# Kernel optimization log

Hardware: AMD Instinct MI355X
Metric: run time of the kernel (lower is better)

## Reference

```python
"""Hybrid streaming-encoder residual block (Hymba-style parallel head groups).

One trunk layer (DEPTH = 1) followed by a final RMSNorm:
  h   = RMSNorm(x)
  P   = h @ w_in     single combined projection whose columns are partitioned into
                     [sb_q | sb_k | sb_v | ret_q | ret_k | ret_v | ret_gate]
  A   = stick-breaking attention on group 1 (16 heads x 128), strictly causal, no positions
  R   = chunkwise-recurrent multi-scale retention on group 2 (8 heads x 256), rotary q/k,
        per-head GroupNorm, swish output gate
  x   = x + concat(RMSNorm_g(A), R) @ w_out
  x   = x + relu(RMSNorm(x) @ w_up)^2 @ w_down
  out = RMSNorm(x)
Inputs: x (BATCH, SEQ, D_MODEL) float32 plus per-layer parameters stacked on a leading
DEPTH axis. Output: (BATCH, SEQ, D_MODEL).
"""
import jax, jax.numpy as jnp
from jax import lax

D_MODEL = 4096
BATCH = 2
SEQ = 8192
DEPTH = 1

CHUNK = 64
Q_BLOCK = 128
SB_HEADS = 16
SB_HEAD_DIM = 128
SB_WIDTH = SB_HEADS * SB_HEAD_DIM
RET_HEADS = 8
RET_HEAD_DIM = 256
RET_WIDTH = RET_HEADS * RET_HEAD_DIM
MIX_WIDTH = SB_WIDTH + RET_WIDTH
IN_WIDTH = 3 * SB_WIDTH + 4 * RET_WIDTH
D_FF = 4 * D_MODEL
ROPE_BASE = 10000.0
EPS = 1e-6


def rms_norm(x, g):
    xf = x.astype(jnp.float32)
    y = xf * lax.rsqrt(jnp.mean(xf * xf, axis=-1, keepdims=True) + EPS)
    return (y * g.astype(jnp.float32)).astype(x.dtype)


def to_heads(t, n_heads):
    b, s, w = t.shape
    return t.reshape(b, s, n_heads, w // n_heads).transpose(0, 2, 1, 3)


def from_heads(t):
    b, h, s, d = t.shape
    return t.transpose(0, 2, 1, 3).reshape(b, s, h * d)


def stick_breaking_attention(q, k, v):
    """q, k, v: (B, H, S, Dh). A[t,s] = beta[t,s] * prod_{s<j<t} (1 - beta[t,j]), s < t."""
    b, h, s, dh = q.shape
    scale = dh ** -0.5
    outs = []
    for start in range(0, s, Q_BLOCK):
        end = start + Q_BLOCK
        qb = q[:, :, start:end]
        kp = k[:, :, :end]
        vp = v[:, :, :end]
        z = jnp.einsum('bhqd,bhkd->bhqk', qb, kp).astype(jnp.float32) * scale
        t_pos = start + jnp.arange(Q_BLOCK)[:, None]
        s_pos = jnp.arange(end)[None, :]
        mask = s_pos < t_pos
        log_beta = jax.nn.log_sigmoid(z)
        log_one_minus = jnp.where(mask, log_beta - z, 0.0)
        tail = lax.cumsum(log_one_minus, axis=3, reverse=True) - log_one_minus
        a = jnp.where(mask, jnp.exp(log_beta + tail), 0.0)
        outs.append(jnp.einsum('bhqk,bhkd->bhqd', a.astype(vp.dtype), vp))
    return jnp.concatenate(outs, axis=2)


def rotary(x, pos):
    """x: (B, H, S, D) float32, pos: (S,) int32 absolute positions."""
    half = x.shape[-1] // 2
    inv_freq = ROPE_BASE ** (-jnp.arange(half, dtype=jnp.float32) / half)
    ang = pos.astype(jnp.float32)[:, None] * inv_freq[None, :]
    cos, sin = jnp.cos(ang), jnp.sin(ang)
    x1, x2 = x[..., :half], x[..., half:]
    return jnp.concatenate([x1 * cos - x2 * sin, x2 * cos + x1 * sin], axis=-1)


def retention_chunkwise(q, k, v):
    """Multi-scale retention, chunkwise-recurrent form. q, k: (B,H,S,Dk), v: (B,H,S,Dv), float32."""
    b, h, s, dk = q.shape
    dv = v.shape[-1]
    n = s // CHUNK
    log_gamma = jnp.log1p(-(2.0 ** (-5.0 - jnp.arange(h, dtype=jnp.float32))))
    idx = jnp.arange(CHUNK, dtype=jnp.float32)
    rel = idx[:, None] - idx[None, :]
    decay_mask = jnp.where(rel >= 0.0,
                           jnp.exp(log_gamma[:, None, None] * jnp.maximum(rel, 0.0)), 0.0)
    q_decay = jnp.exp(log_gamma[:, None] * (idx + 1.0))
    k_decay = jnp.exp(log_gamma[:, None] * (CHUNK - 1.0 - idx))
    chunk_decay = jnp.exp(log_gamma * CHUNK)

    qc = q.reshape(b, h, n, CHUNK, dk)
    kc = k.reshape(b, h, n, CHUNK, dk)
    vc = v.reshape(b, h, n, CHUNK, dv)
    scores = jnp.einsum('bhncd,bhnmd->bhncm', qc, kc) * decay_mask[None, :, None]
    inner = jnp.einsum('bhncm,bhnme->bhnce', scores, vc)

    def step(state, xs):
        q_i, k_i, v_i = xs
        cross = jnp.einsum('bhcd,bhde->bhce', q_i, state) * q_decay[None, :, :, None]
        state = state * chunk_decay[None, :, None, None] + jnp.einsum(
            'bhcd,bhce->bhde', k_i * k_decay[None, :, :, None], v_i)
        return state, cross

    xs = (jnp.moveaxis(qc, 2, 0), jnp.moveaxis(kc, 2, 0), jnp.moveaxis(vc, 2, 0))
    state0 = jnp.zeros((b, h, dk, dv), jnp.float32)
    _, cross = lax.scan(step, state0, xs)
    cross = jnp.moveaxis(cross, 0, 2)
    return (inner + cross).reshape(b, h, s, dv)


def head_group_norm(y, g):
    """Per-head layer normalisation of (B,H,S,D), then flatten heads and apply gain."""
    mu = jnp.mean(y, axis=-1, keepdims=True)
    yc = y - mu
    yn = yc * lax.rsqrt(jnp.mean(yc * yc, axis=-1, keepdims=True) + EPS)
    return from_heads(yn) * g.astype(jnp.float32)


def setup_inputs(seed: int = 0) -> dict:
    key = jax.random.key(seed)
    ks = jax.random.split(key, 10)
    f32 = jnp.float32

    def gain(k, n):
        return 1.0 + 0.02 * jax.random.normal(k, (DEPTH, n), f32)

    return {
        "x": jax.random.normal(ks[0], (BATCH, SEQ, D_MODEL), f32),
        "attn_norm_g": gain(ks[1], D_MODEL),
        "w_in": jax.random.normal(ks[2], (DEPTH, D_MODEL, IN_WIDTH), f32) * D_MODEL ** -0.5,
        "sb_norm_g": gain(ks[3], SB_WIDTH),
        "ret_norm_g": gain(ks[4], RET_WIDTH),
        "w_out": jax.random.normal(ks[5], (DEPTH, MIX_WIDTH, D_MODEL), f32) * MIX_WIDTH ** -0.5,
        "mlp_norm_g": gain(ks[6], D_MODEL),
        "w_up": jax.random.normal(ks[7], (DEPTH, D_MODEL, D_FF), f32) * D_MODEL ** -0.5,
        "w_down": jax.random.normal(ks[8], (DEPTH, D_FF, D_MODEL), f32) * D_FF ** -0.5,
        "final_norm_g": 1.0 + 0.02 * jax.random.normal(ks[9], (D_MODEL,), f32),
    }


def reference(x, attn_norm_g, w_in, sb_norm_g, ret_norm_g, w_out, mlp_norm_g, w_up, w_down,
              final_norm_g):
    s = x.shape[1]
    pos = jnp.arange(s, dtype=jnp.int32)
    for l in range(DEPTH):
        h = rms_norm(x, attn_norm_g[l])
        proj = h @ w_in[l]
        o = 0
        sb_q = proj[..., o:o + SB_WIDTH]; o += SB_WIDTH
        sb_k = proj[..., o:o + SB_WIDTH]; o += SB_WIDTH
        sb_v = proj[..., o:o + SB_WIDTH]; o += SB_WIDTH
        r_q = proj[..., o:o + RET_WIDTH]; o += RET_WIDTH
        r_k = proj[..., o:o + RET_WIDTH]; o += RET_WIDTH
        r_v = proj[..., o:o + RET_WIDTH]; o += RET_WIDTH
        r_g = proj[..., o:o + RET_WIDTH]

        sb = stick_breaking_attention(to_heads(sb_q, SB_HEADS), to_heads(sb_k, SB_HEADS),
                                      to_heads(sb_v, SB_HEADS))
        sb = rms_norm(from_heads(sb), sb_norm_g[l])

        rq = rotary(to_heads(r_q, RET_HEADS).astype(jnp.float32), pos)
        rk = rotary(to_heads(r_k, RET_HEADS).astype(jnp.float32), pos) * RET_HEAD_DIM ** -0.5
        rv = to_heads(r_v, RET_HEADS).astype(jnp.float32)
        ret = head_group_norm(retention_chunkwise(rq, rk, rv), ret_norm_g[l])
        ret = (jax.nn.silu(r_g.astype(jnp.float32)) * ret).astype(x.dtype)

        mixed = jnp.concatenate([sb.astype(x.dtype), ret], axis=-1)
        x = x + mixed @ w_out[l]

        h2 = rms_norm(x, mlp_norm_g[l])
        x = x + jnp.square(jax.nn.relu(h2 @ w_up[l])) @ w_down[l]
    return rms_norm(x, final_norm_g)
```

## Files before the change

### kernel.hip

```cpp
#include <hip/hip_runtime.h>
#include <cstdio>
#include <cstdint>

namespace pg8 {
#define PG8_LAS __attribute__((address_space(3)))
typedef unsigned short bf16_t;
typedef short bf16x8 __attribute__((ext_vector_type(8)));
typedef float f32x4 __attribute__((ext_vector_type(4)));
typedef unsigned u32x4 __attribute__((ext_vector_type(4)));
constexpr int BM = 256, BK = 64, HALF = 128, HTB = HALF * BK * 2, STAGE_BYTES = 8 * HTB, NXCD = 8, WGM = 8;

__host__ __device__ __forceinline__ int lds_byte(int r, int c) { const int st = (r >> 4) * 2 + (c >> 5), rr = r & 15, cc = c & 31, ob = rr * 64 + cc * 2; return st * 1024 + (ob ^ (((ob >> 9) & 1) << 5)); }
__host__ __device__ __forceinline__ void stage_rc(int b, int& R, int& C) { const int st = b / 1024, sb = b % 1024, swz = sb ^ (((sb >> 9) & 1) << 5); R = (st >> 1) * 16 + swz / 64; C = (st & 1) * 32 + (swz % 64) / 2; }
__host__ __device__ __forceinline__ int perm32(int rho) { const int n = rho >> 4, i = rho & 15; return 8 * (i >> 2) + 4 * n + (i & 3); }

struct Unit { int pm, pn; };
struct Gemm { const bf16_t* A; const bf16_t* Bt; int M, N, K; };

struct StaticOrder {
    int nM, nN, nwg, G, c;
    __host__ __device__ void init(int M, int N, int G_, int c_) { nM = M / BM; nN = N / BM; nwg = nM * nN; G = G_; c = c_; }
    __host__ __device__ bool next(int i, Unit& u) const {
        const long L = (long)i * G + c; if (L >= nwg) return false;
        int wgid = (int)L; { const int q = nwg / NXCD, r = nwg % NXCD, xcd = wgid % NXCD, off = wgid / NXCD; wgid = (xcd < r ? xcd * (q + 1) : r * (q + 1) + (xcd - r) * q) + off; }
        const int nig = WGM * nN, gid = wgid / nig, fm = gid * WGM, gsz = (nM - fm) < WGM ? (nM - fm) : WGM;
        u.pm = fm + ((wgid % nig) % gsz); u.pn = (wgid % nig) / gsz; return true;
    }
    __device__ __forceinline__ void a_ready(const Unit&) const {}
    __device__ __forceinline__ void done(const Unit&) const {}
};

__device__ __forceinline__ unsigned cvt_pk_bf16(float lo, float hi) { unsigned r; asm volatile("v_cvt_pk_bf16_f32 %0, %1, %2" : "=v"(r) : "v"(lo), "v"(hi)); return r; }

template <class Epi, class Sched, bool ALIGN_EPI = false, bool SP2 = false>
__device__ __forceinline__ void gemm_phase(PG8_LAS unsigned char* lds, const Gemm g, const Sched& S, const Epi& E) {
    const int tid = threadIdx.x, wid = __builtin_amdgcn_readfirstlane(tid >> 6), lane = tid & 63, wr = wid >> 2, wc = wid & 3, fr = lane & 15, fq = lane >> 4;
    const int K = g.K, nt = K / BK;
    unsigned voffA[2], voffB[2];
#pragma unroll
    for (int i = 0; i < 2; ++i) { int R, C; stage_rc(tid * 16 + i * 8192, R, C); const int Rb = Epi::PERM ? ((R & ~31) + perm32(R & 31)) : R;
        voffA[i] = (unsigned)(R * K + C) * 2u; voffB[i] = (unsigned)(Rb * K + C) * 2u; }
    const size_t kstep = (size_t)(BK * 2);
    const size_t hstep = (size_t)HALF * K * 2;
    const size_t tstep = 2 * hstep;
    const unsigned ldsw = (unsigned)wid * 1024u;
    const int aoff = lds_byte(wr * 64 + fr, fq * 8), boff = lds_byte(wc * 32 + fr, fq * 8);
#define PG8_SA(b, h) (((b) * 2 + (h)) * HTB)
#define PG8_SB(b, h) ((4 + (b) * 2 + (h)) * HTB)
#define PG8_STAGE(bufoff, gbase, voff) do { _Pragma("unroll") for (int _i = 0; _i < 2; ++_i) \
        __builtin_amdgcn_global_load_lds((const unsigned*)((const char*)(gbase) + (voff)[_i]), (PG8_LAS unsigned*)(lds + (bufoff) + ldsw + _i * 8192), 16, 0, 0); } while (0)
#define PG8_LDA(dst, b, h) do { _Pragma("unroll") for (int m = 0; m < 4; ++m) _Pragma("unroll") for (int k = 0; k < 2; ++k) dst[m][k] = *(const PG8_LAS bf16x8*)(lds + PG8_SA(b, h) + aoff + m * 2048 + k * 1024); } while (0)
#define PG8_LDB(dst, b, h) do { _Pragma("unroll") for (int n = 0; n < 2; ++n) _Pragma("unroll") for (int k = 0; k < 2; ++k) dst[n][k] = *(const PG8_LAS bf16x8*)(lds + PG8_SB(b, h) + boff + n * 2048 + k * 1024); } while (0)
#define PG8_MMA(ai, bj, At, Bt) do { __builtin_amdgcn_s_setprio(1); _Pragma("unroll") for (int m = 0; m < 4; ++m) _Pragma("unroll") for (int n = 0; n < 2; ++n) _Pragma("unroll") for (int k = 0; k < 2; ++k) \
        acc[ai][bj][m][n] = __builtin_amdgcn_mfma_f32_16x16x32_bf16(Bt[n][k], At[m][k], acc[ai][bj][m][n], 0, 0, 0); __builtin_amdgcn_s_setprio(0); } while (0)
#define PG8_WAIT_V(n) asm volatile("s_waitcnt vmcnt(" #n ")" ::: "memory")
#define PG8_WAIT_L(n) asm volatile("s_waitcnt lgkmcnt(" #n ")" ::: "memory")
#define PG8_BAR __builtin_amdgcn_s_barrier()
#define PG8_SCHED __builtin_amdgcn_sched_barrier(0)
    Unit cur, nxt; int ui = 0;
    if (!S.next(0, cur)) return;
    f32x4 acc[2][2][4][2];
#pragma unroll
    for (int a = 0; a < 2; ++a)
#pragma unroll
        for (int b = 0; b < 2; ++b)
#pragma unroll
            for (int m = 0; m < 4; ++m)
#pragma unroll
                for (int n = 0; n < 2; ++n) acc[a][b][m][n] = (f32x4){0.f, 0.f, 0.f, 0.f};
    bf16x8 At[4][2], B0[2][2], B1[2][2];
    const char* cA = (const char*)g.A + (size_t)cur.pm * tstep; const char* cB = (const char*)g.Bt + (size_t)cur.pn * tstep;
    S.a_ready(cur);
    if constexpr (SP2) {
        PG8_STAGE(PG8_SB(0, 0), cB, voffB); PG8_STAGE(PG8_SB(0, 1), cB + hstep, voffB); PG8_STAGE(PG8_SA(0, 0), cA, voffA); PG8_STAGE(PG8_SA(0, 1), cA + hstep, voffA);
        if (wr == 1) PG8_BAR;
        PG8_WAIT_V(2); PG8_BAR;
        PG8_STAGE(PG8_SB(1, 0), cB + kstep, voffB); PG8_STAGE(PG8_SA(1, 0), cA + kstep, voffA); PG8_STAGE(PG8_SB(1, 1), cB + hstep + kstep, voffB);
        PG8_WAIT_V(6); PG8_BAR;
    } else {
        PG8_STAGE(PG8_SB(0, 0), cB, voffB); PG8_STAGE(PG8_SA(0, 0), cA, voffA); PG8_STAGE(PG8_SB(0, 1), cB + hstep, voffB); PG8_STAGE(PG8_SA(0, 1), cA + hstep, voffA);
        if (wr == 1) PG8_BAR;
        PG8_WAIT_V(4); PG8_BAR;
        PG8_STAGE(PG8_SB(1, 0), cB + kstep, voffB); PG8_STAGE(PG8_SA(1, 0), cA + kstep, voffA); PG8_STAGE(PG8_SB(1, 1), cB + hstep + kstep, voffB);
        PG8_WAIT_V(6); PG8_BAR;
    }
    for (;;) {
        const bool has_next = S.next(ui + 1, nxt);
        const char* nA = has_next ? (const char*)g.A + (size_t)nxt.pm * tstep : cA; const char* nB = has_next ? (const char*)g.Bt + (size_t)nxt.pn * tstep : cB;
        for (int t = 0; t < nt; t += 2) {
            const bool last = (t == nt - 2);
            const char* a1 = cA + (size_t)(t + 1) * kstep;
            const char* a2 = last ? nA : cA + (size_t)(t + 2) * kstep; const char* b2 = last ? nB : cB + (size_t)(t + 2) * kstep;
            const char* a3 = a2 + kstep; const char* b3 = b2 + kstep;
            if (last && has_next) S.a_ready(nxt);
            if constexpr (SP2) {
            PG8_LDB(B0, 0, 0); PG8_LDB(B1, 0, 1); PG8_SCHED; PG8_LDA(At, 0, 0); PG8_STAGE(PG8_SA(1, 1), a1 + hstep, voffA);
            PG8_WAIT_V(8); PG8_WAIT_L(0); PG8_BAR; PG8_MMA(0, 0, At, B0); PG8_MMA(0, 1, At, B1); PG8_BAR; PG8_SCHED;
            PG8_LDA(At, 0, 1); PG8_STAGE(PG8_SB(0, 0), b2, voffB); PG8_STAGE(PG8_SB(0, 1), b2 + hstep, voffB); PG8_STAGE(PG8_SA(0, 0), a2, voffA);
            PG8_WAIT_V(8); PG8_WAIT_L(0); PG8_BAR; PG8_MMA(1, 0, At, B0); PG8_MMA(1, 1, At, B1); PG8_BAR; PG8_SCHED;
            PG8_LDB(B0, 1, 0); PG8_LDB(B1, 1, 1); PG8_SCHED; PG8_LDA(At, 1, 0); PG8_STAGE(PG8_SA(0, 1), a2 + hstep, voffA);
            PG8_WAIT_V(8); PG8_WAIT_L(0); PG8_BAR; PG8_MMA(0, 0, At, B0); PG8_MMA(0, 1, At, B1); PG8_BAR; PG8_SCHED;
            PG8_LDA(At, 1, 1); PG8_STAGE(PG8_SB(1, 0), b3, voffB); PG8_STAGE(PG8_SB(1, 1), b3 + hstep, voffB); PG8_STAGE(PG8_SA(1, 0), a3, voffA);
            PG8_WAIT_V(8); PG8_WAIT_L(0); PG8_BAR; PG8_MMA(1, 0, At, B0); PG8_MMA(1, 1, At, B1); PG8_BAR; PG8_SCHED;
            } else {
            PG8_LDB(B0, 0, 0); PG8_SCHED; PG8_LDA(At, 0, 0); PG8_STAGE(PG8_SA(1, 1), a1 + hstep, voffA);
            PG8_WAIT_L(8); PG8_BAR; PG8_WAIT_L(0); PG8_MMA(0, 0, At, B0); PG8_BAR; PG8_SCHED;
            PG8_LDB(B1, 0, 1); PG8_STAGE(PG8_SB(0, 0), b2, voffB);
            PG8_BAR; PG8_WAIT_L(0); PG8_MMA(0, 1, At, B1); PG8_BAR;
            PG8_LDA(At, 0, 1); PG8_STAGE(PG8_SA(0, 0), a2, voffA);
            PG8_BAR; PG8_WAIT_L(0); PG8_MMA(1, 0, At, B0); PG8_BAR; PG8_SCHED;
            PG8_STAGE(PG8_SB(0, 1), b2 + hstep, voffB);
            PG8_WAIT_V(6); PG8_BAR; PG8_MMA(1, 1, At, B1); PG8_BAR;
            PG8_LDB(B0, 1, 0); PG8_SCHED; PG8_LDA(At, 1, 0); PG8_STAGE(PG8_SA(0, 1), a2 + hstep, voffA);
            PG8_WAIT_L(8); PG8_BAR; PG8_WAIT_L(0); PG8_MMA(0, 0, At, B0); PG8_BAR; PG8_SCHED;
            PG8_LDB(B1, 1, 1); PG8_STAGE(PG8_SB(1, 0), b3, voffB);
            PG8_BAR; PG8_WAIT_L(0); PG8_MMA(0, 1, At, B1); PG8_BAR;
            PG8_LDA(At, 1, 1); PG8_STAGE(PG8_SA(1, 0), a3, voffA);
            PG8_BAR; PG8_WAIT_L(0); PG8_MMA(1, 0, At, B0); PG8_BAR; PG8_SCHED;
            PG8_STAGE(PG8_SB(1, 1), b3 + hstep, voffB);
            PG8_WAIT_V(6); PG8_BAR; PG8_MMA(1, 1, At, B1); PG8_BAR;
            }
        }
        if constexpr (ALIGN_EPI) { if (wr == 0) PG8_BAR; }
        E(acc, cur, wr, wc, fr, fq); S.done(cur);
        if (!has_next) break;
#pragma unroll
        for (int a = 0; a < 2; ++a)
#pragma unroll
            for (int b = 0; b < 2; ++b)
#pragma unroll
                for (int m = 0; m < 4; ++m)
#pragma unroll
                    for (int n = 0; n < 2; ++n) acc[a][b][m][n] = (f32x4){0.f, 0.f, 0.f, 0.f};
        cur = nxt; cA = nA; cB = nB; ++ui;
        if constexpr (ALIGN_EPI) { if (wr == 1) PG8_BAR; }
    }
    PG8_WAIT_V(0);
    if constexpr (!ALIGN_EPI) { if (wr == 0) PG8_BAR; }
    PG8_BAR;
#undef PG8_SA
#undef PG8_SB
#undef PG8_STAGE
#undef PG8_LDA
#undef PG8_LDB
#undef PG8_MMA
#undef PG8_WAIT_V
#undef PG8_WAIT_L
#undef PG8_BAR
#undef PG8_SCHED
}
}

constexpr int NWAVES = 8;
#ifndef MK_N_LAUNCHES
#define MK_N_LAUNCHES 1
#endif
constexpr int PER_PHASE = 11;
constexpr int N_LAUNCHES = MK_N_LAUNCHES;

constexpr int BATCH = 2, T = 8192, D = 4096, M = BATCH * T;
constexpr int SBH = 16, SBD = 128, RH = 8, RD = 256;
constexpr int NIN = 14336, FF = 16384;
constexpr int C_SBQ = 0, C_SBK = 2048, C_SBV = 4096, C_RQ = 6144, C_RK = 8192, C_RV = 10240, C_RG = 12288;
constexpr float EPS = 1e-6f;
constexpr float QSCALE = 0.12751743082459868f;

constexpr size_t MiB = 1u << 20;
constexpr size_t WS_CTL = 0, CTL_ZERO_BYTES = 1 * MiB;
constexpr size_t WS_XN = 1 * MiB;
constexpr size_t WS_WIN = 129 * MiB;
constexpr size_t WS_WOUT = 241 * MiB;
constexpr size_t WS_PROJ = 273 * MiB;
constexpr size_t WS_MIX = 721 * MiB;
constexpr size_t WS_ROPE = 849 * MiB;
constexpr size_t WS_STATE = 857 * MiB;
constexpr size_t WS_WUP = 129 * MiB;
constexpr size_t WS_HID = 273 * MiB;
constexpr size_t WS_WDOWN = 785 * MiB;
constexpr size_t WS_END = 921 * MiB;
constexpr int CW_TMO = 0, CW_CODE = 1, CW_BAR = 4096;

constexpr int RING_OFF = 0, RING_BYTES = 135168;
constexpr int LDSCTL_OFF = RING_BYTES, MISC_OFF = LDSCTL_OFF + 320;
constexpr int LDS_BYTES = 147456;

#define GAS __attribute__((address_space(1)))
#define LAS __attribute__((address_space(3)))
typedef unsigned short bf16;
typedef unsigned v4u __attribute__((ext_vector_type(4)));
typedef unsigned v2u __attribute__((ext_vector_type(2)));
typedef float f32x4 __attribute__((ext_vector_type(4)));
typedef GAS unsigned gu32;
#define RLX_AGENT __ATOMIC_RELAXED, __HIP_MEMORY_SCOPE_AGENT
#define LDS_WAIT() asm volatile("s_waitcnt lgkmcnt(0)" ::: "memory")
#define VM_WAIT() asm volatile("s_waitcnt vmcnt(0)" ::: "memory")
__device__ __forceinline__ unsigned f2bf(float f) { unsigned u = __builtin_bit_cast(unsigned, f); return (u + 0x7fffu + ((u >> 16) & 1u)) >> 16; }
__device__ __forceinline__ unsigned pk2(float lo, float hi) { return f2bf(lo) | (f2bf(hi) << 16); }
__device__ __forceinline__ float bf_lo(unsigned w) { return __builtin_bit_cast(float, w << 16); }
__device__ __forceinline__ float bf_hi(unsigned w) { return __builtin_bit_cast(float, w & 0xffff0000u); }

#define XB_TMO      128
#define XB_XCNT(j)  (256  + 64 * (j))
#define XB_XSUB(j)  (1280 + 64 * (j))
#define XB_XGEN(j)  (2304 + 64 * (j))
#define XB_TOP      3328
#define XB_TOPGEN   3392
#define XCD_BAR_WORDS 3456
#define XB_SPIN_CAP (1u << 18)

__device__ __forceinline__ unsigned xb_ld(unsigned* p)              { return __hip_atomic_load(p, __ATOMIC_RELAXED, __HIP_MEMORY_SCOPE_AGENT); }
__device__ __forceinline__ unsigned xb_add(unsigned* p, unsigned v) { return __hip_atomic_fetch_add(p, v, __ATOMIC_RELAXED, __HIP_MEMORY_SCOPE_AGENT); }
__device__ __forceinline__ unsigned xb_xcc_id() { return (unsigned)__builtin_amdgcn_s_getreg((3 << 11) | 20) & 0xFu; }
#define XB_SPIN(cond, bar) do { unsigned _sp = 0; while (cond) { __builtin_amdgcn_s_sleep(1); \
    if ((++_sp & 255u) == 0u) { if (xb_ld(&(bar)[XB_TMO])) break; if (_sp > XB_SPIN_CAP) { atomicAdd(&(bar)[XB_TMO], 1u); break; } } } } while (0)

struct XcdBarrier {
    unsigned* bar; unsigned x;
    volatile LAS unsigned* st;
};
__device__ __forceinline__ XcdBarrier xcd_barrier_post(unsigned* bar, volatile LAS unsigned* st) {
    XcdBarrier b; b.bar = bar; b.x = xb_xcc_id(); b.st = st;
    if (threadIdx.x == 0) (void)xb_add(&bar[XB_XCNT(b.x)], 1u);
    return b;
}
__device__ __forceinline__ void xcd_barrier_complete(unsigned* bar, unsigned x, unsigned& nloc, unsigned& nx) {
    const unsigned G = gridDim.x * gridDim.y * gridDim.z;
    unsigned sum, cnt, mine, sp = 0u;
    for (;;) {
        sum = 0u; cnt = 0u; mine = 0u;
#pragma unroll
        for (unsigned j = 0; j < 16; ++j) { const unsigned c = xb_ld(&bar[XB_XCNT(j)]); sum += c; cnt += (c > 0u) ? 1u : 0u; mine = (j == x) ? c : mine; }
        if (sum == G) break;
        __builtin_amdgcn_s_sleep(1);
        if ((++sp & 255u) == 0u) { if (xb_ld(&bar[XB_TMO])) break; if (sp > XB_SPIN_CAP) { atomicAdd(&bar[XB_TMO], 1u); break; } }
    }
    nloc = mine > 0u ? mine : 1u; nx = cnt > 0u ? cnt : 1u;
}
__device__ __forceinline__ void xcd_barrier(const XcdBarrier& b) {
    asm volatile("s_waitcnt vmcnt(0)" ::: "memory");
    __syncthreads();
    if (threadIdx.x == 0) {
        unsigned* bar = b.bar;
        __builtin_amdgcn_s_waitcnt(0);
        unsigned nloc = b.st[0], nx = b.st[1];
        if (nloc == 0u) { xcd_barrier_complete(bar, b.x, nloc, nx); b.st[0] = nloc; b.st[1] = nx; }
        const unsigned old = xb_add(&bar[XB_XSUB(b.x)], 1u);
        const unsigned gen = old / nloc;
        if (old + 1u == (gen + 1u) * nloc) {
            __builtin_amdgcn_fence(__ATOMIC_RELEASE, "agent");
            asm volatile("s_waitcnt vmcnt(0)" ::: "memory");
            const unsigned og = xb_add(&bar[XB_TOP], 1u);
            const unsigned tg = og / nx;
            if (og + 1u == (tg + 1u) * nx) xb_add(&bar[XB_TOPGEN], 1u);
            else XB_SPIN(xb_ld(&bar[XB_TOPGEN]) == tg, bar);
            __builtin_amdgcn_fence(__ATOMIC_ACQUIRE, "agent");
            xb_add(&bar[XB_XGEN(b.x)], 1u);
            asm volatile("s_waitcnt vmcnt(0)" ::: "memory");
        } else {
            XB_SPIN(xb_ld(&bar[XB_XGEN(b.x)]) == gen, bar);
            __builtin_amdgcn_fence(__ATOMIC_ACQUIRE, "agent");
            asm volatile("s_waitcnt vmcnt(0)" ::: "memory");
        }
    }
    __syncthreads();
}

struct Frame {
    LAS unsigned char* lds;
    volatile LAS unsigned* MISC;
    gu32* ctl;
    int tid, lane, wave;
    int vcu, G;
    const float* x; float* out;
    const float *g_attn, *w_in, *g_sb, *g_ret, *w_out, *g_mlp, *w_up, *w_down, *g_fin;
    bf16 *XN, *WIN, *WOUT, *PROJ, *MIX, *WUP, *HID, *WDOWN;
    float *SBO, *ROPE, *UT; bf16* ST;
};

__device__ __forceinline__ float wave_sum(float v) {
#pragma unroll
    for (int o = 1; o < 64; o <<= 1) v += __shfl_xor(v, o);
    return v;
}
__device__ __forceinline__ void p0_transpose_item(const float* W, int K, int N, bf16* WT, LAS float* scr, int item, int lane) {
    const int nblk = N / 32, kb = item / nblk, nb = item % nblk, k0 = 64 * kb, n0 = 32 * nb;
#pragma unroll 8
    for (int i = 0; i < 32; ++i) { const int kk = 2 * i + (lane >> 5); scr[kk * 33 + (lane & 31)] = W[(size_t)(k0 + kk) * N + n0 + (lane & 31)]; }
    LDS_WAIT(); asm volatile("" ::: "memory");
    const int c = lane & 7;
#pragma unroll
    for (int j = 0; j < 4; ++j) { const int n = (lane >> 3) + 8 * j; const LAS float* s = scr + (8 * c) * 33 + n;
        v4u o; o.x = pk2(s[0 * 33], s[1 * 33]); o.y = pk2(s[2 * 33], s[3 * 33]); o.z = pk2(s[4 * 33], s[5 * 33]); o.w = pk2(s[6 * 33], s[7 * 33]);
        *(GAS v4u*)(WT + (size_t)(n0 + n) * K + k0 + 8 * c) = o; }
    LDS_WAIT(); asm volatile("" ::: "memory");
}
__device__ __forceinline__ void transpose_matrix(Frame& F, const float* W, int K, int N, bf16* WT) {
    LAS float* scr = (LAS float*)(F.lds + RING_OFF + F.wave * 16384);
    const int gw = F.vcu * NWAVES + F.wave, NGW = F.G * NWAVES;
    const int nitems = (K / 64) * (N / 32);
    for (int it = gw; it < nitems; it += NGW) p0_transpose_item(W, K, N, WT, scr, it, F.lane);
}
template <int NJ, bool OUT_BF16>
__device__ __forceinline__ void rms_row(const float* xrow, const float* g, void* orow, int lane) {
    const GAS f32x4* xr = (const GAS f32x4*)xrow + lane;
    f32x4 v[NJ]; float s = 0.f;
#pragma unroll
    for (int j = 0; j < NJ; ++j) { v[j] = xr[64 * j]; s += (v[j].x * v[j].x + v[j].y * v[j].y) + (v[j].z * v[j].z + v[j].w * v[j].w); }
    const float rstd = 1.0f / sqrtf(wave_sum(s) * (1.f / (256.f * NJ)) + EPS);
    const GAS f32x4* gr = (const GAS f32x4*)g + lane;
#pragma unroll
    for (int j = 0; j < NJ; ++j) { const f32x4 gg = gr[64 * j]; const f32x4 y = v[j] * rstd * gg;
        if constexpr (OUT_BF16) { v2u o; o.x = pk2(y.x, y.y); o.y = pk2(y.z, y.w); ((GAS v2u*)orow)[lane + 64 * j] = o; }
        else ((GAS f32x4*)orow)[lane + 64 * j] = y; }
}

__constant__ float c_log2g[8] = { -0.04580368961312479f, -0.02272007650008353f, -0.011315313227834146f, -0.005646563141142063f,
                                  -0.0028205190623786626f, -0.0014095702546713536f, -0.0007046129765893727f, -0.0003522634716290214f };
struct EpiProj {
    static constexpr bool PERM = true, AFTER_DRAIN = false;
    bf16* O; const float* rope;
    __device__ __forceinline__ void operator()(const pg8::f32x4 (&acc)[2][2][4][2], const pg8::Unit& u, int wr, int wc, int fr, int fq) const {
        const int kind = u.pn >> 3;
        const int row0 = u.pm * 256 + wr * 64 + fr, col0 = u.pn * 256 + wc * 32 + 8 * fq;
        if (kind == 3 || kind == 4) {
            const float L = c_log2g[u.pn & 7] * (kind == 3 ? 1.f : -1.f), mul = (kind == 3) ? 1.f : 0.0625f;
            const int i0 = wc * 32 + 8 * fq;
#pragma unroll
            for (int ai = 0; ai < 2; ++ai)
#pragma unroll
                for (int m = 0; m < 4; ++m) {
                    const int row = row0 + ai * 128 + m * 16, pos = row & (T - 1), tl = row & 255;
                    const float sc = __builtin_amdgcn_exp2f((float)(tl + 1) * L) * mul;
                    const float* cp = rope + (size_t)pos * 128 + i0; const float* sp = cp + (size_t)T * 128;
                    const f32x4 c0 = *(const f32x4*)cp, c1 = *(const f32x4*)(cp + 4), s0 = *(const f32x4*)sp, s1 = *(const f32x4*)(sp + 4);
                    const f32x4 a0 = acc[ai][0][m][0], a1 = acc[ai][0][m][1], b0 = acc[ai][1][m][0], b1 = acc[ai][1][m][1];
                    const f32x4 y0 = (a0 * c0 - b0 * s0) * sc, y1 = (a1 * c1 - b1 * s1) * sc, z0 = (b0 * c0 + a0 * s0) * sc, z1 = (b1 * c1 + a1 * s1) * sc;
                    bf16* rowp = O + (size_t)row * NIN + col0;
                    v4u w; w.x = pg8::cvt_pk_bf16(y0[0], y0[1]); w.y = pg8::cvt_pk_bf16(y0[2], y0[3]); w.z = pg8::cvt_pk_bf16(y1[0], y1[1]); w.w = pg8::cvt_pk_bf16(y1[2], y1[3]);
                    *(v4u*)rowp = w;
                    v4u w2; w2.x = pg8::cvt_pk_bf16(z0[0], z0[1]); w2.y = pg8::cvt_pk_bf16(z0[2], z0[3]); w2.z = pg8::cvt_pk_bf16(z1[0], z1[1]); w2.w = pg8::cvt_pk_bf16(z1[2], z1[3]);
                    *(v4u*)(rowp + 128) = w2;
                }
        } else {
            const float sc = (kind == 0) ? QSCALE : 1.f;
#pragma unroll
            for (int ai = 0; ai < 2; ++ai)
#pragma unroll
                for (int m = 0; m < 4; ++m) { bf16* rowp = O + (size_t)(row0 + ai * 128 + m * 16) * NIN + col0;
#pragma unroll
                    for (int bj = 0; bj < 2; ++bj) { f32x4 v0 = acc[ai][bj][m][0] * sc, v1 = acc[ai][bj][m][1] * sc;
                        if (kind == 6) {
#pragma unroll
                            for (int j = 0; j < 4; ++j) { v0[j] = v0[j] * __builtin_amdgcn_rcpf(1.f + __builtin_amdgcn_exp2f(-1.4426950408889634f * v0[j]));
                                                          v1[j] = v1[j] * __builtin_amdgcn_rcpf(1.f + __builtin_amdgcn_exp2f(-1.4426950408889634f * v1[j])); } }
                        v4u w; w.x = pg8::cvt_pk_bf16(v0[0], v0[1]); w.y = pg8::cvt_pk_bf16(v0[2], v0[3]); w.z = pg8::cvt_pk_bf16(v1[0], v1[1]); w.w = pg8::cvt_pk_bf16(v1[2], v1[3]);
                        *(v4u*)(rowp + bj * 128) = w; } }
        }
    }
};
struct EpiResF32 {
    static constexpr bool PERM = false, AFTER_DRAIN = false;
    const float* base; float* out; int ldc;
    __device__ __forceinline__ void operator()(const pg8::f32x4 (&acc)[2][2][4][2], const pg8::Unit& u, int wr, int wc, int fr, int fq) const {
        const int row0 = u.pm * 256 + wr * 64 + fr, col0 = u.pn * 256 + wc * 32 + 4 * fq;
#pragma unroll
        for (int ai = 0; ai < 2; ++ai)
#pragma unroll
            for (int m = 0; m < 4; ++m) { const size_t off = (size_t)(row0 + ai * 128 + m * 16) * ldc + col0;
#pragma unroll
                for (int bj = 0; bj < 2; ++bj)
#pragma unroll
                    for (int n = 0; n < 2; ++n) { const f32x4 b = *(const f32x4*)(base + off + bj * 128 + n * 16); *(f32x4*)(out + off + bj * 128 + n * 16) = b + acc[ai][bj][m][n]; } }
    }
};
struct EpiRelu2 {
    static constexpr bool PERM = true, AFTER_DRAIN = false;
    bf16* O; int ldc;
    __device__ __forceinline__ void operator()(const pg8::f32x4 (&acc)[2][2][4][2], const pg8::Unit& u, int wr, int wc, int fr, int fq) const {
        const int row0 = u.pm * 256 + wr * 64 + fr, col0 = u.pn * 256 + wc * 32 + 8 * fq;
#pragma unroll
        for (int ai = 0; ai < 2; ++ai)
#pragma unroll
            for (int m = 0; m < 4; ++m) { bf16* rowp = O + (size_t)(row0 + ai * 128 + m * 16) * ldc + col0;
#pragma unroll
                for (int bj = 0; bj < 2; ++bj) { f32x4 v0 = acc[ai][bj][m][0], v1 = acc[ai][bj][m][1];
#pragma unroll
                    for (int j = 0; j < 4; ++j) { const float a = fmaxf(v0[j], 0.f), b = fmaxf(v1[j], 0.f); v0[j] = a * a; v1[j] = b * b; }
                    v4u w; w.x = pg8::cvt_pk_bf16(v0[0], v0[1]); w.y = pg8::cvt_pk_bf16(v0[2], v0[3]); w.z = pg8::cvt_pk_bf16(v1[0], v1[1]); w.w = pg8::cvt_pk_bf16(v1[2], v1[3]);
                    *(v4u*)(rowp + bj * 128) = w; } }
    }
};

__device__ __forceinline__ void p0_prologue(Frame& F) {
    transpose_matrix(F, F.w_in, D, NIN, F.WIN);
    transpose_matrix(F, F.w_out, D, D, F.WOUT);
    const int gw = F.vcu * NWAVES + F.wave, NGW = F.G * NWAVES;
    for (int m = gw; m < M; m += NGW) rms_row<16, true>(F.x + (size_t)m * D, F.g_attn, F.XN + (size_t)m * D, F.lane);
    for (int e = (F.vcu * NWAVES + F.wave) * 64 + F.lane; e < T * 128; e += NGW * 64) {
        const int pos = e >> 7, i = e & 127;
        const double inv = exp2(-(double)i * 0.10381025296523007);
        const double rev = (double)pos * inv * 0.15915494309189535;
        const float fr = (float)(rev - floor(rev));
        F.ROPE[e] = __builtin_amdgcn_cosf(fr); F.ROPE[(size_t)T * 128 + e] = __builtin_amdgcn_sinf(fr);
    }
}

__device__ __forceinline__ void sb_naive_phase(Frame& F) {
    const int gw = F.vcu * NWAVES + F.wave, NGW = F.G * NWAVES;
    const int lane = F.lane, ql = lane >> 2, part = lane & 3;
    for (int w = gw; w < 32 * 512; w += NGW) {
        const int bh = w & 31; const int j = (w >> 5) / 64, g0 = (w >> 5) % 64;
        const int grp = (j & 1) ? 511 - (g0 + 64 * (j - 1)) : g0 + 64 * j;
        const int b = bh >> 4, h = bh & 15, t0 = grp * 16, t = t0 + ql;
        const bf16* base = F.PROJ + (size_t)b * T * NIN + h * SBD + part * 32;
        float q[32], o[32];
        { const GAS v4u* qp = (const GAS v4u*)(base + (size_t)t * NIN + C_SBQ);
#pragma unroll
          for (int c = 0; c < 4; ++c) { const v4u v = qp[c];
              q[8 * c + 0] = bf_lo(v.x); q[8 * c + 1] = bf_hi(v.x); q[8 * c + 2] = bf_lo(v.y); q[8 * c + 3] = bf_hi(v.y);
              q[8 * c + 4] = bf_lo(v.z); q[8 * c + 5] = bf_hi(v.z); q[8 * c + 6] = bf_lo(v.w); q[8 * c + 7] = bf_hi(v.w); } }
#pragma unroll
        for (int i = 0; i < 32; ++i) o[i] = 0.f;
        float R = 1.f;
        for (int s = t0 + 14; s >= 0; --s) {
            const GAS v4u* kp = (const GAS v4u*)(base + (size_t)s * NIN + C_SBK);
            const GAS v4u* vp = (const GAS v4u*)(base + (size_t)s * NIN + C_SBV);
            v4u kv[4], vv[4];
#pragma unroll
            for (int c = 0; c < 4; ++c) { kv[c] = kp[c]; vv[c] = vp[c]; }
            float dot = 0.f;
#pragma unroll
            for (int c = 0; c < 4; ++c) {
                dot += q[8 * c + 0] * bf_lo(kv[c].x) + q[8 * c + 1] * bf_hi(kv[c].x) + q[8 * c + 2] * bf_lo(kv[c].y) + q[8 * c + 3] * bf_hi(kv[c].y)
                     + q[8 * c + 4] * bf_lo(kv[c].z) + q[8 * c + 5] * bf_hi(kv[c].z) + q[8 * c + 6] * bf_lo(kv[c].w) + q[8 * c + 7] * bf_hi(kv[c].w); }
            dot += __shfl_xor(dot, 1); dot += __shfl_xor(dot, 2);
            const float z2 = fminf(fmaxf(dot, -100.f), 100.f);
            const float e = __builtin_amdgcn_exp2f(-z2), beta = 1.f / (1.f + e), omb = e * beta;
            const bool valid = s < t;
            const float a = valid ? beta * R : 0.f; R = valid ? R * omb : R;
#pragma unroll
            for (int c = 0; c < 4; ++c) {
                o[8 * c + 0] += a * bf_lo(vv[c].x); o[8 * c + 1] += a * bf_hi(vv[c].x); o[8 * c + 2] += a * bf_lo(vv[c].y); o[8 * c + 3] += a * bf_hi(vv[c].y);
                o[8 * c + 4] += a * bf_lo(vv[c].z); o[8 * c + 5] += a * bf_hi(vv[c].z); o[8 * c + 6] += a * bf_lo(vv[c].w); o[8 * c + 7] += a * bf_hi(vv[c].w); }
        }
        GAS f32x4* op = (GAS f32x4*)(F.SBO + (size_t)(b * T + t) * 2048 + h * SBD + part * 32);
#pragma unroll
        for (int c = 0; c < 8; ++c) op[c] = (f32x4){o[4 * c], o[4 * c + 1], o[4 * c + 2], o[4 * c + 3]};
    }
}

__device__ __forceinline__ void ret_naive_phase(Frame& F) {
    const int gw = F.vcu * NWAVES + F.wave, NGW = F.G * NWAVES;
    const int lane = F.lane, ql = lane >> 4, part = lane & 15;
    for (int w = gw; w < 16 * 2048; w += NGW) {
        const int bh = w & 15; const int j = (w >> 4) / 128, g0 = (w >> 4) % 128;
        const int grp = (j & 1) ? 2047 - (g0 + 128 * (j - 1)) : g0 + 128 * j;
        const int b = bh >> 3, h = bh & 7, t0 = grp * 4, t = t0 + ql;
        const bf16* base = F.PROJ + (size_t)b * T * NIN + h * RD + part * 16;
        const float Lc = c_log2g[h] * 256.f;
        float q[16], o[16];
        { const GAS v4u* qp = (const GAS v4u*)(base + (size_t)t * NIN + C_RQ);
#pragma unroll
          for (int c = 0; c < 2; ++c) { const v4u v = qp[c];
              q[8 * c + 0] = bf_lo(v.x); q[8 * c + 1] = bf_hi(v.x); q[8 * c + 2] = bf_lo(v.y); q[8 * c + 3] = bf_hi(v.y);
              q[8 * c + 4] = bf_lo(v.z); q[8 * c + 5] = bf_hi(v.z); q[8 * c + 6] = bf_lo(v.w); q[8 * c + 7] = bf_hi(v.w); } }
#pragma unroll
        for (int i = 0; i < 16; ++i) o[i] = 0.f;
        const int ct = t >> 8;
        for (int s = t0 + 3; s >= 0; --s) {
            const GAS v4u* kp = (const GAS v4u*)(base + (size_t)s * NIN + C_RK);
            const GAS v4u* vp = (const GAS v4u*)(base + (size_t)s * NIN + C_RV);
            v4u kv[2], vv[2];
#pragma unroll
            for (int c = 0; c < 2; ++c) { kv[c] = kp[c]; vv[c] = vp[c]; }
            float dot = 0.f;
#pragma unroll
            for (int c = 0; c < 2; ++c) {
                dot += q[8 * c + 0] * bf_lo(kv[c].x) + q[8 * c + 1] * bf_hi(kv[c].x) + q[8 * c + 2] * bf_lo(kv[c].y) + q[8 * c + 3] * bf_hi(kv[c].y)
                     + q[8 * c + 4] * bf_lo(kv[c].z) + q[8 * c + 5] * bf_hi(kv[c].z) + q[8 * c + 6] * bf_lo(kv[c].w) + q[8 * c + 7] * bf_hi(kv[c].w); }
            dot += __shfl_xor(dot, 1); dot += __shfl_xor(dot, 2); dot += __shfl_xor(dot, 4); dot += __shfl_xor(dot, 8);
            const float cw = __builtin_amdgcn_exp2f(Lc * (float)(ct - (s >> 8)));
            const float a = (s <= t) ? dot * cw : 0.f;
#pragma unroll
            for (int c = 0; c < 2; ++c) {
                o[8 * c + 0] += a * bf_lo(vv[c].x); o[8 * c + 1] += a * bf_hi(vv[c].x); o[8 * c + 2] += a * bf_lo(vv[c].y); o[8 * c + 3] += a * bf_hi(vv[c].y);
                o[8 * c + 4] += a * bf_lo(vv[c].z); o[8 * c + 5] += a * bf_hi(vv[c].z); o[8 * c + 6] += a * bf_lo(vv[c].w); o[8 * c + 7] += a * bf_hi(vv[c].w); }
        }
        float s1 = 0.f;
#pragma unroll
        for (int i = 0; i < 16; ++i) s1 += o[i];
        s1 += __shfl_xor(s1, 1); s1 += __shfl_xor(s1, 2); s1 += __shfl_xor(s1, 4); s1 += __shfl_xor(s1, 8);
        const float mu = s1 * (1.f / 256.f); float s2 = 0.f;
#pragma unroll
        for (int i = 0; i < 16; ++i) { o[i] -= mu; s2 += o[i] * o[i]; }
        s2 += __shfl_xor(s2, 1); s2 += __shfl_xor(s2, 2); s2 += __shfl_xor(s2, 4); s2 += __shfl_xor(s2, 8);
        const float rstd = 1.0f / sqrtf(s2 * (1.f / 256.f) + EPS);
        const GAS v4u* gp = (const GAS v4u*)(base + (size_t)t * NIN + C_RG);
        const float* gn = F.g_ret + h * RD + part * 16;
        float gt[16];
#pragma unroll
        for (int c = 0; c < 2; ++c) { const v4u v = gp[c];
            gt[8 * c + 0] = bf_lo(v.x); gt[8 * c + 1] = bf_hi(v.x); gt[8 * c + 2] = bf_lo(v.y); gt[8 * c + 3] = bf_hi(v.y);
            gt[8 * c + 4] = bf_lo(v.z); gt[8 * c + 5] = bf_hi(v.z); gt[8 * c + 6] = bf_lo(v.w); gt[8 * c + 7] = bf_hi(v.w); }
        float y[16];
#pragma unroll
        for (int i = 0; i < 16; ++i) y[i] = o[i] * rstd * gn[i] * gt[i];
        GAS v4u* mp = (GAS v4u*)(F.MIX + (size_t)(b * T + t) * D + 2048 + h * RD + part * 16);
#pragma unroll
        for (int c = 0; c < 2; ++c) { v4u wv; wv.x = pk2(y[8 * c], y[8 * c + 1]); wv.y = pk2(y[8 * c + 2], y[8 * c + 3]); wv.z = pk2(y[8 * c + 4], y[8 * c + 5]); wv.w = pk2(y[8 * c + 6], y[8 * c + 7]); mp[c] = wv; }
    }
}


namespace sba {
using bf16x8 = __attribute__((ext_vector_type(8))) short;
using s16x4  = __attribute__((ext_vector_type(4))) short;
using f32x16 = __attribute__((ext_vector_type(16))) float;
using u32x4  = __attribute__((ext_vector_type(4))) unsigned;
constexpr int DH = 128, KVBLK = 64, LDK = NIN;
constexpr int SHM_V = KVBLK * DH * 2, SHM_K = KVBLK * DH * 2;
#define SBA_KSWZ(row, colB) ((row) * 256 + ((colB) ^ (((row) & 7) << 4)))
#define SBA_SBAR() __builtin_amdgcn_sched_barrier(0)
__device__ __forceinline__ int crow(int r, int hi) { return (r & 3) + 8 * (r >> 2) + 4 * hi; }
__device__ __forceinline__ unsigned cvtpk(float lo, float hi) { unsigned r; asm volatile("v_cvt_pk_bf16_f32 %0, %1, %2" : "=v"(r) : "v"(lo), "v"(hi)); return r; }
__device__ __forceinline__ void qkt(f32x16& p0, f32x16& p1, const char* Ks, const char* Qs, int r32, int hi) {
  p0 = f32x16{}; p1 = f32x16{};
#pragma unroll
  for (int d0 = 0; d0 < 8; ++d0) { const int cb = (d0 * 16 + hi * 8) * 2;
    const bf16x8 b0 = *reinterpret_cast<const bf16x8*>(Ks + SBA_KSWZ(r32, cb));
    const bf16x8 b1 = *reinterpret_cast<const bf16x8*>(Ks + SBA_KSWZ(32 + r32, cb));
    const bf16x8 q = *reinterpret_cast<const bf16x8*>(Qs + d0 * 1024);
    p0 = __builtin_amdgcn_mfma_f32_32x32x16_bf16(b0, q, p0, 0, 0, 0);
    p1 = __builtin_amdgcn_mfma_f32_32x32x16_bf16(b1, q, p1, 0, 0, 0); }
}
__device__ __forceinline__ int v_st(int k, int c) { const int kk = (k & ~0xC) | ((k & 4) << 1) | ((k & 8) >> 1); return ((kk >> 3) * 4 + (c >> 5)) * 512 + ((kk & 7) * 32 + (c & 31)) * 2; }
__device__ __forceinline__ int v_rd_base(int lane) { return ((lane & 3) << 3) | (((lane >> 2) & 3) << 6) | (((lane >> 4) & 1) << 5) | (((lane >> 5) & 1) << 8); }
constexpr int v_rd_off(int d0, int ks, int half) { return d0 * 512 + ks * 4096 + half * 2048; }
template <int OFF> __device__ __forceinline__ s16x4 tr_read(int vb) {
  s16x4 r; asm volatile("ds_read_b64_tr_b16 %0, %1 offset:%2" : "=&v"(r) : "v"(vb), "i"(OFF) : "memory"); return r;
}
template <int D0> __device__ __forceinline__ void pv_one(f32x16& od, int vb, bf16x8 pa0, bf16x8 pa1, bf16x8 pa2, bf16x8 pa3) {
  const s16x4 l0 = tr_read<v_rd_off(D0, 0, 0)>(vb), h0 = tr_read<v_rd_off(D0, 0, 1)>(vb), l1 = tr_read<v_rd_off(D0, 1, 0)>(vb), h1 = tr_read<v_rd_off(D0, 1, 1)>(vb);
  const s16x4 l2 = tr_read<v_rd_off(D0, 2, 0)>(vb), h2 = tr_read<v_rd_off(D0, 2, 1)>(vb), l3 = tr_read<v_rd_off(D0, 3, 0)>(vb), h3 = tr_read<v_rd_off(D0, 3, 1)>(vb);
  asm volatile("s_waitcnt lgkmcnt(0)" ::: "memory"); SBA_SBAR();
#define SBA_PK(L, H) (bf16x8){L[0], L[1], L[2], L[3], H[0], H[1], H[2], H[3]}
  od = __builtin_amdgcn_mfma_f32_32x32x16_bf16(pa0, SBA_PK(l0, h0), od, 0, 0, 0);
  od = __builtin_amdgcn_mfma_f32_32x32x16_bf16(pa1, SBA_PK(l1, h1), od, 0, 0, 0);
  od = __builtin_amdgcn_mfma_f32_32x32x16_bf16(pa2, SBA_PK(l2, h2), od, 0, 0, 0);
  od = __builtin_amdgcn_mfma_f32_32x32x16_bf16(pa3, SBA_PK(l3, h3), od, 0, 0, 0);
#undef SBA_PK
}
template <bool MASKED>
__device__ __forceinline__ void sb_weights(f32x16& p0, f32x16& p1, float& R, int hi, int lim) {
#pragma unroll
  for (int r = 0; r < 16; ++r) {
    const float e0 = __builtin_amdgcn_exp2f(-p0[r]), e1 = __builtin_amdgcn_exp2f(-p1[r]);
    float b0 = __builtin_amdgcn_rcpf(1.f + e0), b1 = __builtin_amdgcn_rcpf(1.f + e1);
    if (MASKED) { b0 = (crow(r, hi) < lim) ? b0 : 0.f; b1 = (32 + crow(r, hi) < lim) ? b1 : 0.f; }
    p0[r] = b0; p1[r] = b1;
  }
  float run = R;
#pragma unroll
  for (int G = 7; G >= 0; --G) {
    float gp;
    if (G < 4) gp = ((1.f - p0[4 * G]) * (1.f - p0[4 * G + 1])) * ((1.f - p0[4 * G + 2]) * (1.f - p0[4 * G + 3]));
    else       gp = ((1.f - p1[4 * G - 16]) * (1.f - p1[4 * G - 15])) * ((1.f - p1[4 * G - 14]) * (1.f - p1[4 * G - 13]));
    const auto rr = __builtin_amdgcn_permlane32_swap(__float_as_uint(gp), __float_as_uint(gp), false, false);
    const float glo = __uint_as_float(rr[0]), ghi = __uint_as_float(rr[1]);
    float t = run * (hi ? 1.f : ghi);
    if (G < 4) {
      const float a3 = p0[4 * G + 3] * t; t -= a3; const float a2 = p0[4 * G + 2] * t; t -= a2; const float a1 = p0[4 * G + 1] * t; t -= a1; const float a0 = p0[4 * G] * t;
      p0[4 * G] = a0; p0[4 * G + 1] = a1; p0[4 * G + 2] = a2; p0[4 * G + 3] = a3;
    } else {
      const int g = G - 4;
      const float a3 = p1[4 * g + 3] * t; t -= a3; const float a2 = p1[4 * g + 2] * t; t -= a2; const float a1 = p1[4 * g + 1] * t; t -= a1; const float a0 = p1[4 * g] * t;
      p1[4 * g] = a0; p1[4 * g + 1] = a1; p1[4 * g + 2] = a2; p1[4 * g + 3] = a3;
    }
    run *= glo * ghi;
  }
  R = run;
}
__device__ __forceinline__ void pack_p(const f32x16& p0, const f32x16& p1, bf16x8& pa0, bf16x8& pa1, bf16x8& pa2, bf16x8& pa3) {
#define SBA_PK4(P, BASE, OUT) do { unsigned a0 = cvtpk(P[BASE + 0], P[BASE + 1]), a1 = cvtpk(P[BASE + 2], P[BASE + 3]);   \
    unsigned b0 = cvtpk(P[BASE + 4], P[BASE + 5]), b1 = cvtpk(P[BASE + 6], P[BASE + 7]);                              \
    auto r0 = __builtin_amdgcn_permlane32_swap(a0, b0, false, false); auto r1 = __builtin_amdgcn_permlane32_swap(a1, b1, false, false); \
    u32x4 w = {r0[0], r1[0], r0[1], r1[1]}; OUT = *reinterpret_cast<bf16x8*>(&w); } while (0)
  SBA_PK4(p0, 0, pa0); SBA_PK4(p0, 8, pa1); SBA_PK4(p1, 0, pa2); SBA_PK4(p1, 8, pa3);
#undef SBA_PK4
}
__device__ __forceinline__ void unit(const bf16* __restrict__ Qh, const bf16* __restrict__ Kh, const bf16* __restrict__ Vh, float* __restrict__ Oh, int q0, char* lds) {
  const int tid = threadIdx.x, wid = tid >> 6, lane = tid & 63, r32 = lane & 31, hi = lane >> 5;
  char* V_lds = lds; char* K_lds = lds + 2 * SHM_V;
  volatile int* flags = (volatile int*)(lds + LDSCTL_OFF);
  char* Qs = lds + 2 * SHM_V + 2 * SHM_K + wid * 8192 + lane * 16;
  f32x16 o[4] = {};
  const int qrow0 = q0 + wid * 32;
  __syncthreads();
  { const bf16* Qw = Qh + (size_t)(qrow0 + r32) * LDK + hi * 8;
#pragma unroll
    for (int d0 = 0; d0 < 8; ++d0) *reinterpret_cast<bf16x8*>(Qs + d0 * 1024) = *reinterpret_cast<const bf16x8*>(Qw + d0 * 16); }
  const int sr = tid >> 4, sc = (tid & 15) * 8, vst0 = v_st(sr, sc), vst1 = v_st(32 + sr, sc);
  const int vb0 = (int)(uintptr_t)V_lds + v_rd_base(lane);
  bf16x8 vs0, vs1, ks0, ks1;
#define SBA_SLOAD(k0) do { vs0 = *reinterpret_cast<const bf16x8*>(&Vh[(size_t)((k0) + sr) * LDK + sc]); vs1 = *reinterpret_cast<const bf16x8*>(&Vh[(size_t)((k0) + 32 + sr) * LDK + sc]); \
    ks0 = *reinterpret_cast<const bf16x8*>(&Kh[(size_t)((k0) + sr) * LDK + sc]); ks1 = *reinterpret_cast<const bf16x8*>(&Kh[(size_t)((k0) + 32 + sr) * LDK + sc]); } while (0)
#define SBA_SWRITE(b) do { *(bf16x8*)(V_lds + (b) * SHM_V + vst0) = vs0; *(bf16x8*)(V_lds + (b) * SHM_V + vst1) = vs1; const int kc = sc * 2; \
    *(bf16x8*)(K_lds + (b) * SHM_K + SBA_KSWZ(sr, kc)) = ks0; *(bf16x8*)(K_lds + (b) * SHM_K + SBA_KSWZ(32 + sr, kc)) = ks1; } while (0)
  const int NT = (q0 + 256) / KVBLK;
  float R = 1.f;
  SBA_SLOAD((NT - 1) * KVBLK); asm volatile("s_waitcnt vmcnt(0)" ::: "memory"); SBA_SWRITE(0); __syncthreads();
  for (int j = 0; j < NT; ++j) {
    const int k0 = (NT - 1 - j) * KVBLK, buf = j & 1;
    if (j + 1 < NT) SBA_SLOAD(k0 - KVBLK);
    const int lim = qrow0 + r32 - k0;
    const bool live = __any(R != 0.f);
    if (k0 < qrow0 + 32 && live) {
      f32x16 p0, p1; bf16x8 pa0, pa1, pa2, pa3;
      qkt(p0, p1, K_lds + buf * SHM_K, Qs, r32, hi);
      if (k0 + KVBLK <= qrow0) sb_weights<false>(p0, p1, R, hi, lim); else sb_weights<true>(p0, p1, R, hi, lim);
      pack_p(p0, p1, pa0, pa1, pa2, pa3);
      const int vb = vb0 + buf * SHM_V;
      pv_one<0>(o[0], vb, pa0, pa1, pa2, pa3); pv_one<1>(o[1], vb, pa0, pa1, pa2, pa3); pv_one<2>(o[2], vb, pa0, pa1, pa2, pa3); pv_one<3>(o[3], vb, pa0, pa1, pa2, pa3);
    }
    { const int al = __any(R != 0.f) ? 1 : 0; if (lane == 0) flags[wid] = al; }
    if (j + 1 < NT) { asm volatile("s_waitcnt vmcnt(0)" ::: "memory"); SBA_SWRITE(buf ^ 1); }
    __syncthreads();
    int alive = 0;
#pragma unroll
    for (int w = 0; w < 8; ++w) alive |= flags[w];
    if (!alive) break;
    flags = (volatile int*)(lds + LDSCTL_OFF + ((j + 1) & 1) * 32);
  }
  float* Ow = Oh + (size_t)qrow0 * 2048;
#pragma unroll
  for (int r = 0; r < 16; ++r) { const int orow = crow(r, hi);
#pragma unroll
    for (int d0 = 0; d0 < 4; ++d0) Ow[(size_t)orow * 2048 + d0 * 32 + r32] = o[d0][r]; }
#undef SBA_SLOAD
#undef SBA_SWRITE
}
}

__device__ __forceinline__ void sb_fast_phase(Frame& F) {
  for (int p = blockIdx.x; p < 512; p += F.G) {
    const int bh = p >> 4, x = p & 15, b = bh >> 4, h = bh & 15;
    const bf16* base = F.PROJ + (size_t)b * T * NIN + h * SBD;
    float* Oh = F.SBO + (size_t)b * T * 2048 + h * SBD;
    sba::unit(base + C_SBQ, base + C_SBK, base + C_SBV, Oh, (31 - x) * 256, (char*)F.lds);
    sba::unit(base + C_SBQ, base + C_SBK, base + C_SBV, Oh, x * 256, (char*)F.lds);
  }
  __syncthreads();
}


namespace ret {
using sba::bf16x8; using sba::s16x4; using sba::f32x16; using sba::u32x4; using sba::crow; using sba::v_st; using sba::v_rd_base; using sba::v_rd_off; using sba::tr_read;
constexpr int IMG = 16384;
template <int D0, int KS> __device__ __forceinline__ bf16x8 tr_frag(int vb) {
  const s16x4 l = tr_read<v_rd_off(D0, KS, 0)>(vb), h = tr_read<v_rd_off(D0, KS, 1)>(vb);
  return (bf16x8){l[0], l[1], l[2], l[3], h[0], h[1], h[2], h[3]};
}
template <bool VST> __device__ __forceinline__ void stage_tile(const bf16* __restrict__ src, size_t pitch, char* dst, int tid) {
  const int sr = tid >> 4, sc = (tid & 15) * 8;
  bf16x8 v[4];
#pragma unroll
  for (int i = 0; i < 4; ++i) v[i] = *reinterpret_cast<const bf16x8*>(src + (size_t)(sr + 32 * (i & 1)) * pitch + (i >> 1) * 128 + sc);
#pragma unroll
  for (int i = 0; i < 4; ++i) { const int row = sr + 32 * (i & 1); const int off = VST ? v_st(row, sc) : SBA_KSWZ(row, sc * 2);
    *reinterpret_cast<bf16x8*>(dst + (i >> 1) * IMG + off) = v[i]; }
}
template <int KS> __device__ __forceinline__ void passA_step(f32x16 (&acc)[2][4], int vbV, int vbK) {
  const bf16x8 a0 = tr_frag<0, KS>(vbV), a1 = tr_frag<1, KS>(vbV);
  const bf16x8 b0 = tr_frag<0, KS>(vbK), b1 = tr_frag<1, KS>(vbK), b2 = tr_frag<2, KS>(vbK), b3 = tr_frag<3, KS>(vbK);
  asm volatile("s_waitcnt lgkmcnt(0)" ::: "memory"); SBA_SBAR();
  acc[0][0] = __builtin_amdgcn_mfma_f32_32x32x16_bf16(a0, b0, acc[0][0], 0, 0, 0); acc[0][1] = __builtin_amdgcn_mfma_f32_32x32x16_bf16(a0, b1, acc[0][1], 0, 0, 0);
  acc[0][2] = __builtin_amdgcn_mfma_f32_32x32x16_bf16(a0, b2, acc[0][2], 0, 0, 0); acc[0][3] = __builtin_amdgcn_mfma_f32_32x32x16_bf16(a0, b3, acc[0][3], 0, 0, 0);
  acc[1][0] = __builtin_amdgcn_mfma_f32_32x32x16_bf16(a1, b0, acc[1][0], 0, 0, 0); acc[1][1] = __builtin_amdgcn_mfma_f32_32x32x16_bf16(a1, b1, acc[1][1], 0, 0, 0);
  acc[1][2] = __builtin_amdgcn_mfma_f32_32x32x16_bf16(a1, b2, acc[1][2], 0, 0, 0); acc[1][3] = __builtin_amdgcn_mfma_f32_32x32x16_bf16(a1, b3, acc[1][3], 0, 0, 0);
}
__device__ __forceinline__ void unitA(const bf16* __restrict__ Kc, const bf16* __restrict__ Vc, float* __restrict__ UT, char* lds) {
  const int tid = threadIdx.x, wid = tid >> 6, lane = tid & 63, r32 = lane & 31, hi = lane >> 5, wr = wid >> 1, wc = wid & 1;
  f32x16 acc[2][4] = {};
  const int vbase = (int)(uintptr_t)lds + v_rd_base(lane);
  const int vbK = vbase + wc * IMG;
  const int vbV = vbase + 2 * IMG + (wr >> 1) * IMG + (wr & 1) * 1024;
  for (int tt = 0; tt < 4; ++tt) {
    __syncthreads();
    stage_tile<true>(Kc + (size_t)tt * 64 * NIN, NIN, lds, tid);
    stage_tile<true>(Vc + (size_t)tt * 64 * NIN, NIN, lds + 2 * IMG, tid);
    __syncthreads();
    passA_step<0>(acc, vbV, vbK); passA_step<1>(acc, vbV, vbK); passA_step<2>(acc, vbV, vbK); passA_step<3>(acc, vbV, vbK);
  }
#pragma unroll
  for (int a = 0; a < 2; ++a)
#pragma unroll
    for (int bb = 0; bb < 4; ++bb)
#pragma unroll
      for (int r = 0; r < 16; ++r) UT[(size_t)(64 * wr + 32 * a + crow(r, hi)) * 256 + 128 * wc + 32 * bb + r32] = acc[a][bb][r];
}
constexpr int KP = 528, KPAD_BYTES = 64 * KP;
__device__ __forceinline__ void stage_rows(const bf16* __restrict__ src, size_t pitch, char* dst, int tid) {
  const int sr = tid >> 5, sc = (tid & 31) * 8;
  bf16x8 v[4];
#pragma unroll
  for (int i = 0; i < 4; ++i) v[i] = *reinterpret_cast<const bf16x8*>(src + (size_t)(sr + 16 * i) * pitch + sc);
#pragma unroll
  for (int i = 0; i < 4; ++i) *reinterpret_cast<bf16x8*>(dst + (sr + 16 * i) * KP + sc * 2) = v[i];
}
__device__ __forceinline__ void qkt256(f32x16& p0, f32x16& p1, const char* Kl, const char* Qs) {
  p0 = f32x16{}; p1 = f32x16{};
#pragma unroll
  for (int ks = 0; ks < 16; ++ks) {
    const bf16x8 b0 = *reinterpret_cast<const bf16x8*>(Kl + ks * 32);
    const bf16x8 b1 = *reinterpret_cast<const bf16x8*>(Kl + 32 * KP + ks * 32);
    const bf16x8 q = *reinterpret_cast<const bf16x8*>(Qs + ks * 1024);
    p0 = __builtin_amdgcn_mfma_f32_32x32x16_bf16(b0, q, p0, 0, 0, 0);
    p1 = __builtin_amdgcn_mfma_f32_32x32x16_bf16(b1, q, p1, 0, 0, 0); }
}
template <int I> __device__ __forceinline__ void cross_piece(f32x16& oi, const bf16* __restrict__ ST, char* lds, const char* Sl, const char* Qs, int tid) {
  __syncthreads();
  stage_rows(ST + (size_t)(64 * I) * 256, 256, lds + 98304, tid);
  __syncthreads();
#pragma unroll
  for (int ks = 0; ks < 16; ++ks) {
    const bf16x8 bfr = *reinterpret_cast<const bf16x8*>(Sl + ks * 32);
    const bf16x8 q = *reinterpret_cast<const bf16x8*>(Qs + ks * 1024);
    oi = __builtin_amdgcn_mfma_f32_32x32x16_bf16(q, bfr, oi, 0, 0, 0); }
}
__device__ __forceinline__ void unitC(const bf16* __restrict__ Qc, const bf16* __restrict__ Kc, const bf16* __restrict__ Vc, const bf16* __restrict__ Gc, const bf16* __restrict__ ST, bool has_state,
                                      const float* __restrict__ gn, bf16* __restrict__ Mc, int r0, char* lds) {
  const int tid = threadIdx.x, wid = tid >> 6, lane = tid & 63, r32 = lane & 31, hi = lane >> 5, rg = wid & 3, dh = wid >> 2;
  f32x16 o[4] = {};
  const int qrow0 = r0 + 32 * rg;
  char* Qs = lds + rg * 16384 + lane * 16;
  const char* Kl = lds + 98304 + r32 * KP + hi * 16;
  const char* Sl = lds + 98304 + (dh * 32 + r32) * KP + hi * 16;
  __syncthreads();
  { const bf16* Qw = Qc + (size_t)(qrow0 + r32) * NIN + hi * 8;
#pragma unroll
    for (int k8 = 0; k8 < 8; ++k8) { const int ks = dh * 8 + k8; *reinterpret_cast<bf16x8*>(Qs + ks * 1024) = *reinterpret_cast<const bf16x8*>(Qw + ks * 16); } }
  if (has_state) {
    cross_piece<0>(o[0], ST, lds, Sl, Qs, tid); cross_piece<1>(o[1], ST, lds, Sl, Qs, tid); cross_piece<2>(o[2], ST, lds, Sl, Qs, tid); cross_piece<3>(o[3], ST, lds, Sl, Qs, tid);
  }
  const int ntile = (r0 + 128) / 64;
  const int vb0 = (int)(uintptr_t)lds + 65536 + v_rd_base(lane) + dh * 512;
  for (int kt = 0; kt < ntile; ++kt) {
    const int k0 = kt * 64;
    __syncthreads();
    stage_rows(Kc + (size_t)k0 * NIN, NIN, lds + 98304, tid);
    stage_tile<true>(Vc + (size_t)k0 * NIN, NIN, lds + 65536, tid);
    __syncthreads();
    if (k0 <= qrow0 + 31) {
      f32x16 p0, p1; bf16x8 pa0, pa1, pa2, pa3;
      qkt256(p0, p1, Kl, Qs);
      if (k0 + 63 > qrow0) {
        const int lim = qrow0 + r32 - k0 + 1;
#pragma unroll
        for (int r = 0; r < 16; ++r) { p0[r] = (crow(r, hi) < lim) ? p0[r] : 0.f; p1[r] = (32 + crow(r, hi) < lim) ? p1[r] : 0.f; }
      }
      sba::pack_p(p0, p1, pa0, pa1, pa2, pa3);
      sba::pv_one<0>(o[0], vb0, pa0, pa1, pa2, pa3); sba::pv_one<2>(o[1], vb0, pa0, pa1, pa2, pa3);
      sba::pv_one<0>(o[2], vb0 + IMG, pa0, pa1, pa2, pa3); sba::pv_one<2>(o[3], vb0 + IMG, pa0, pa1, pa2, pa3);
    }
  }
  __syncthreads();
  float* Ol = (float*)lds;
#pragma unroll
  for (int i = 0; i < 4; ++i)
#pragma unroll
    for (int r = 0; r < 16; ++r) Ol[(32 * rg + crow(r, hi)) * 256 + (2 * i + dh) * 32 + r32] = o[i][r];
  __syncthreads();
  int le = lane; asm volatile("" : "+v"(le));
  const f32x4 gg = *(const f32x4*)(gn + le * 4);
  for (int rr = 0; rr < 16; ++rr) {
    const int row = wid * 16 + rr;
    const f32x4 v = *(const f32x4*)(Ol + row * 256 + le * 4);
    const float mu = wave_sum((v.x + v.y) + (v.z + v.w)) * (1.f / 256.f);
    const f32x4 d = v - mu;
    const float var = wave_sum((d.x * d.x + d.y * d.y) + (d.z * d.z + d.w * d.w)) * (1.f / 256.f);
    const float rstd = 1.0f / sqrtf(var + EPS);
    const v2u gw = *(const v2u*)(Gc + (size_t)(r0 + row) * NIN + le * 4);
    const f32x4 y = d * rstd * gg * (f32x4){bf_lo(gw.x), bf_hi(gw.x), bf_lo(gw.y), bf_hi(gw.y)};
    v2u ow; ow.x = pk2(y.x, y.y); ow.y = pk2(y.z, y.w);
    *(v2u*)(Mc + (size_t)(r0 + row) * D + le * 4) = ow;
  }
}
}

__device__ __forceinline__ void ret_passA_phase(Frame& F) {
  for (int u = blockIdx.x; u < 16 * 32; u += F.G) {
    const int bh = u >> 5, c = u & 31, b = bh >> 3, h = bh & 7;
    const bf16* base = F.PROJ + ((size_t)b * T + (size_t)c * 256) * NIN + h * RD;
    ret::unitA(base + C_RK, base + C_RV, F.UT + (size_t)u * 65536, (char*)F.lds);
  }
  __syncthreads();
}
__device__ __forceinline__ void ret_scan_phase(Frame& F) {
  const int gt = (F.vcu * NWAVES + F.wave) * 64 + F.lane, NT_ = F.G * NWAVES * 64;
  for (int e = gt; e < 16 * 16384; e += NT_) {
    const int bh = e >> 14, q = e & 16383, h = bh & 7;
    const float gC = __builtin_amdgcn_exp2f(c_log2g[h] * 256.f);
    const float* up = F.UT + (size_t)bh * 32 * 65536 + q * 4;
    bf16* sp = F.ST + (size_t)bh * 32 * 65536 + q * 4;
    f32x4 s = (f32x4){0.f, 0.f, 0.f, 0.f};
#pragma unroll 8
    for (int c = 0; c < 32; ++c) {
      v2u w; w.x = pk2(s.x, s.y); w.y = pk2(s.z, s.w);
      *(GAS v2u*)(sp + (size_t)c * 65536) = w;
      const f32x4 u = *(const GAS f32x4*)(up + (size_t)c * 65536);
      s = (s + u) * gC;
    }
  }
}
__device__ __forceinline__ void ret_passC_phase(Frame& F) {
  for (int u = blockIdx.x; u < 16 * 32; u += F.G) {
    const int bh = u >> 5, c = u & 31, b = bh >> 3, h = bh & 7;
    const size_t tok0 = (size_t)b * T + (size_t)c * 256;
    const bf16* base = F.PROJ + tok0 * NIN + h * RD;
    const bf16* ST = F.ST + (size_t)u * 65536;
    bf16* Mc = F.MIX + tok0 * D + 2048 + h * RD;
    ret::unitC(base + C_RQ, base + C_RK, base + C_RV, base + C_RG, ST, c != 0, F.g_ret + h * RD, Mc, 0, (char*)F.lds);
    ret::unitC(base + C_RQ, base + C_RK, base + C_RV, base + C_RG, ST, c != 0, F.g_ret + h * RD, Mc, 128, (char*)F.lds);
  }
  __syncthreads();
}

struct Args { const float* in[10]; float* out; unsigned char* ws; int ph_lo, ph_hi, li, pad; };
__global__ void __launch_bounds__(NWAVES * 64, 2) hymba_fwd(Args args) {
    extern __shared__ __attribute__((aligned(16))) unsigned char lds[];
    Frame F;
    F.lds = (LAS unsigned char*)lds;
    F.MISC = (volatile LAS unsigned*)(F.lds + MISC_OFF);
    F.tid = threadIdx.x; F.lane = F.tid & 63; F.wave = __builtin_amdgcn_readfirstlane(F.tid >> 6);
    F.G = gridDim.x; { const int bx = blockIdx.x; F.vcu = (F.G % 8 == 0) ? (bx % 8) * (F.G / 8) + bx / 8 : bx; }
    unsigned char* ws = args.ws;
    F.ctl = (gu32*)(ws + WS_CTL);
    F.x = args.in[0]; F.g_attn = args.in[1]; F.w_in = args.in[2]; F.g_sb = args.in[3]; F.g_ret = args.in[4]; F.w_out = args.in[5];
    F.g_mlp = args.in[6]; F.w_up = args.in[7]; F.w_down = args.in[8]; F.g_fin = args.in[9]; F.out = args.out;
    F.XN = (bf16*)(ws + WS_XN); F.WIN = (bf16*)(ws + WS_WIN); F.WOUT = (bf16*)(ws + WS_WOUT); F.PROJ = (bf16*)(ws + WS_PROJ); F.MIX = (bf16*)(ws + WS_MIX);
    F.WUP = (bf16*)(ws + WS_WUP); F.HID = (bf16*)(ws + WS_HID); F.WDOWN = (bf16*)(ws + WS_WDOWN);
    F.SBO = (float*)(ws + WS_XN); F.ROPE = (float*)(ws + WS_ROPE); F.UT = (float*)(ws + WS_XN); F.ST = (bf16*)(ws + WS_STATE);
    for (int u = F.tid; u < (LDS_BYTES - LDSCTL_OFF) / 4; u += NWAVES * 64) ((LAS unsigned*)(F.lds + LDSCTL_OFF))[u] = 0u;
    __syncthreads();
    XcdBarrier bar; bar.bar = (unsigned*)(F.ctl + CW_BAR); bar.x = 0; bar.st = nullptr;
    if (N_LAUNCHES != PER_PHASE) bar = xcd_barrier_post((unsigned*)(F.ctl + CW_BAR) + args.li * XCD_BAR_WORDS, F.MISC + 8);
#define GRID_BAR(seam) do { if (N_LAUNCHES == PER_PHASE) { if (F.tid == 0) __hip_atomic_store(F.ctl + CW_TMO, 0xBADBA0u | (unsigned)(seam), RLX_AGENT); } \
    else { xcd_barrier(bar); } } while (0)
    const int lo = args.ph_lo, hi = args.ph_hi;
#define IN(k) (lo <= (k) && (k) < hi)
#define BOTH(k) (IN(k) && IN((k) + 1))
    const int gw = F.vcu * NWAVES + F.wave, NGW = F.G * NWAVES;

    if (IN(0)) { p0_prologue(F); if (BOTH(0)) GRID_BAR(0); }
    if (IN(1)) {
        pg8::Gemm g{F.XN, F.WIN, M, NIN, D}; pg8::StaticOrder S; S.init(M, NIN, F.G, (int)blockIdx.x);
        EpiProj E{F.PROJ, F.ROPE};
        pg8::gemm_phase<EpiProj, pg8::StaticOrder, true, true>(F.lds + RING_OFF, g, S, E);
        if (BOTH(1)) GRID_BAR(1);
    }
    if (IN(2)) { ret_passA_phase(F); if (BOTH(2)) GRID_BAR(2); }
    if (IN(3)) { ret_scan_phase(F); if (BOTH(3)) GRID_BAR(3); }
    if (IN(4)) { sb_fast_phase(F); ret_passC_phase(F); if (BOTH(4)) GRID_BAR(4); }
    if (IN(5)) {
        for (int m = gw; m < M; m += NGW) rms_row<8, true>(F.SBO + (size_t)m * 2048, F.g_sb, F.MIX + (size_t)m * D, F.lane);
        if (BOTH(5)) GRID_BAR(5);
    }
    if (IN(6)) {
        pg8::Gemm g{F.MIX, F.WOUT, M, D, D}; pg8::StaticOrder S; S.init(M, D, F.G, (int)blockIdx.x);
        EpiResF32 E{F.x, F.out, D};
        pg8::gemm_phase<EpiResF32, pg8::StaticOrder, true, true>(F.lds + RING_OFF, g, S, E);
        if (BOTH(6)) GRID_BAR(6);
    }
    if (IN(7)) {
        for (int m = gw; m < M; m += NGW) rms_row<16, true>(F.out + (size_t)m * D, F.g_mlp, F.XN + (size_t)m * D, F.lane);
        transpose_matrix(F, F.w_up, D, FF, F.WUP);
        transpose_matrix(F, F.w_down, FF, D, F.WDOWN);
        if (BOTH(7)) GRID_BAR(7);
    }
    if (IN(8)) {
        pg8::Gemm g{F.XN, F.WUP, M, FF, D}; pg8::StaticOrder S; S.init(M, FF, F.G, (int)blockIdx.x);
        EpiRelu2 E{F.HID, FF};
        pg8::gemm_phase<EpiRelu2, pg8::StaticOrder, true, true>(F.lds + RING_OFF, g, S, E);
        if (BOTH(8)) GRID_BAR(8);
    }
    if (IN(9)) {
        pg8::Gemm g{F.HID, F.WDOWN, M, D, FF}; pg8::StaticOrder S; S.init(M, D, F.G, (int)blockIdx.x);
        EpiResF32 E{F.out, F.out, D};
        pg8::gemm_phase<EpiResF32, pg8::StaticOrder, true, true>(F.lds + RING_OFF, g, S, E);
        if (BOTH(9)) GRID_BAR(9);
    }
    if (IN(10)) {
        for (int m = gw; m < M; m += NGW) rms_row<16, false>(F.out + (size_t)m * D, F.g_fin, F.out + (size_t)m * D, F.lane);
    }
#undef IN
#undef BOTH
}

extern "C" void kernel_launch(void* const* d_in, const int* in_sizes, int n_in, void* d_out, int out_size, void* d_ws, size_t ws_size, hipStream_t stream) {
    static int grid = 0;
    if (grid == 0) {
        if (n_in != 10 || in_sizes[0] != M * D || out_size != M * D || ws_size < WS_END) { fprintf(stderr, "kernel_launch: shape/workspace mismatch (ws %zu, need %zu)\n", ws_size, (size_t)WS_END); grid = -1; return; }
        int dev = 0, cus = 0, per_cu = 0;
        if (hipGetDevice(&dev) != hipSuccess || hipDeviceGetAttribute(&cus, hipDeviceAttributeMultiprocessorCount, dev) != hipSuccess) { grid = -1; return; }
        if (hipFuncSetAttribute((const void*)hymba_fwd, hipFuncAttributeMaxDynamicSharedMemorySize, LDS_BYTES) != hipSuccess) { fprintf(stderr, "kernel_launch: hipFuncSetAttribute failed\n"); grid = -1; return; }
        if (hipOccupancyMaxActiveBlocksPerMultiprocessor(&per_cu, (const void*)hymba_fwd, NWAVES * 64, LDS_BYTES) != hipSuccess || per_cu < 1)
            fprintf(stderr, "kernel_launch: occupancy query reports %d workgroups per CU\n", per_cu);
        (void)hipGetLastError();
        grid = cus;
    }
    if (grid < 0) return;
    if (hipMemsetAsync((char*)d_ws + WS_CTL, 0, CTL_ZERO_BYTES, stream) != hipSuccess) return;
    Args a{};
    for (int i = 0; i < 10; ++i) a.in[i] = (const float*)d_in[i];
    a.out = (float*)d_out; a.ws = (unsigned char*)d_ws;
    if (N_LAUNCHES == 1) {
        a.ph_lo = 0; a.ph_hi = PER_PHASE; a.li = 0;
        hipLaunchKernelGGL(hymba_fwd, dim3(grid), dim3(NWAVES * 64), LDS_BYTES, stream, a);
    } else {
        for (int li = 0; li < PER_PHASE; ++li) {
            a.ph_lo = li; a.ph_hi = li + 1; a.li = 0;
            hipLaunchKernelGGL(hymba_fwd, dim3(grid), dim3(NWAVES * 64), LDS_BYTES, stream, a);
        }
    }
    const hipError_t le = hipPeekAtLastError();
    if (le != hipSuccess) fprintf(stderr, "kernel_launch: launch failed: %s\n", hipGetErrorName(le));
}
```

Before: 6.300 ms.

## Fold RMSNorms into GEMM epilogues, keep residual in bf16, restructure workspace

Removes the standalone RMSNorm passes and folds them into the GEMMs. Row rstd values are computed from partial sums-of-squares emitted by the previous epilogue and applied as row scales, either in the epilogue or through a mid-K accumulator hook for the mixed-input out-projection. Norm gains are folded into the transposed weights, and the residual stream is kept in bf16 (ATT, MLP) rather than f32, which cuts memory traffic. The MLP weights are transposed into the output buffer, the workspace layout is rearranged, and several small load-hoisting tweaks are added. The bf16 residual and row-scaling paths rely on every workgroup owning a single pm row block; otherwise the scale table is filled with NaN, which is a correctness risk.

```diff
diff --git a/kernel.hip b/kernel.hip
--- a/kernel.hip
+++ b/kernel.hip
@@ -18,12 +18,12 @@
 struct Gemm { const bf16_t* A; const bf16_t* Bt; int M, N, K; };
 
 struct StaticOrder {
-    int nM, nN, nwg, G, c;
-    __host__ __device__ void init(int M, int N, int G_, int c_) { nM = M / BM; nN = N / BM; nwg = nM * nN; G = G_; c = c_; }
+    int nM, nN, nwg, G, c, wgm;
+    __host__ __device__ void init(int M, int N, int G_, int c_, int wgm_ = WGM) { nM = M / BM; nN = N / BM; nwg = nM * nN; G = G_; c = c_; wgm = wgm_; }
     __host__ __device__ bool next(int i, Unit& u) const {
         const long L = (long)i * G + c; if (L >= nwg) return false;
         int wgid = (int)L; { const int q = nwg / NXCD, r = nwg % NXCD, xcd = wgid % NXCD, off = wgid / NXCD; wgid = (xcd < r ? xcd * (q + 1) : r * (q + 1) + (xcd - r) * q) + off; }
-        const int nig = WGM * nN, gid = wgid / nig, fm = gid * WGM, gsz = (nM - fm) < WGM ? (nM - fm) : WGM;
+        const int nig = wgm * nN, gid = wgid / nig, fm = gid * wgm, gsz = (nM - fm) < wgm ? (nM - fm) : wgm;
         u.pm = fm + ((wgid % nig) % gsz); u.pn = (wgid % nig) / gsz; return true;
     }
     __device__ __forceinline__ void a_ready(const Unit&) const {}
@@ -32,8 +32,9 @@
 
 __device__ __forceinline__ unsigned cvt_pk_bf16(float lo, float hi) { unsigned r; asm volatile("v_cvt_pk_bf16_f32 %0, %1, %2" : "=v"(r) : "v"(lo), "v"(hi)); return r; }
 
-template <class Epi, class Sched, bool ALIGN_EPI = false, bool SP2 = false>
-__device__ __forceinline__ void gemm_phase(PG8_LAS unsigned char* lds, const Gemm g, const Sched& S, const Epi& E) {
+struct NoKHook { static constexpr bool ACTIVE = false; __device__ __forceinline__ void operator()(int, f32x4 (&)[2][2][4][2], int, int) const {} };
+template <class Epi, class Sched, bool ALIGN_EPI = false, bool SP2 = false, class KHook = NoKHook>
+__device__ __forceinline__ void gemm_phase(PG8_LAS unsigned char* lds, const Gemm g, const Sched& S, const Epi& E, const KHook& KH = KHook()) {
     const int tid = threadIdx.x, wid = __builtin_amdgcn_readfirstlane(tid >> 6), lane = tid & 63, wr = wid >> 2, wc = wid & 3, fr = lane & 15, fq = lane >> 4;
     const int K = g.K, nt = K / BK;
     unsigned voffA[2], voffB[2];
@@ -93,6 +94,7 @@
             const char* a2 = last ? nA : cA + (size_t)(t + 2) * kstep; const char* b2 = last ? nB : cB + (size_t)(t + 2) * kstep;
             const char* a3 = a2 + kstep; const char* b3 = b2 + kstep;
             if (last && has_next) S.a_ready(nxt);
+            if constexpr (KHook::ACTIVE) KH(t, acc, wr, fr);
             if constexpr (SP2) {
             PG8_LDB(B0, 0, 0); PG8_LDB(B1, 0, 1); PG8_SCHED; PG8_LDA(At, 0, 0); PG8_STAGE(PG8_SA(1, 1), a1 + hstep, voffA);
             PG8_WAIT_V(8); PG8_WAIT_L(0); PG8_BAR; PG8_MMA(0, 0, At, B0); PG8_MMA(0, 1, At, B1); PG8_BAR; PG8_SCHED;
@@ -155,8 +157,26 @@
 #ifndef MK_N_LAUNCHES
 #define MK_N_LAUNCHES 1
 #endif
-constexpr int PER_PHASE = 11;
+constexpr int PER_PHASE = 12;
 constexpr int N_LAUNCHES = MK_N_LAUNCHES;
+#ifndef WGM_P1
+#define WGM_P1 8
+#endif
+#ifndef WGM_P6
+#define WGM_P6 8
+#endif
+#ifndef WGM_P8
+#define WGM_P8 8
+#endif
+#ifndef WGM_P9
+#define WGM_P9 8
+#endif
+#ifndef GEMM_SP2
+#define GEMM_SP2 true
+#endif
+#ifndef GEMM_ALIGN
+#define GEMM_ALIGN true
+#endif
 
 constexpr int BATCH = 2, T = 8192, D = 4096, M = BATCH * T;
 constexpr int SBH = 16, SBD = 128, RH = 8, RD = 256;
@@ -169,15 +189,16 @@
 constexpr size_t WS_CTL = 0, CTL_ZERO_BYTES = 1 * MiB;
 constexpr size_t WS_XN = 1 * MiB;
 constexpr size_t WS_WIN = 129 * MiB;
-constexpr size_t WS_WOUT = 241 * MiB;
-constexpr size_t WS_PROJ = 273 * MiB;
-constexpr size_t WS_MIX = 721 * MiB;
-constexpr size_t WS_ROPE = 849 * MiB;
-constexpr size_t WS_STATE = 857 * MiB;
-constexpr size_t WS_WUP = 129 * MiB;
-constexpr size_t WS_HID = 273 * MiB;
-constexpr size_t WS_WDOWN = 785 * MiB;
-constexpr size_t WS_END = 921 * MiB;
+constexpr size_t WS_MIX = 129 * MiB;
+constexpr size_t WS_MLP = 1 * MiB;
+constexpr size_t WS_WOUT = 257 * MiB;
+constexpr size_t WS_PROJ = 289 * MiB;
+constexpr size_t WS_HID = 289 * MiB;
+constexpr size_t WS_ROPE = 801 * MiB;
+constexpr size_t WS_STATE = 809 * MiB;
+constexpr size_t WS_ATT = 801 * MiB;
+constexpr size_t WS_PART1 = 929 * MiB;
+constexpr size_t WS_END = 935 * MiB;
 constexpr int CW_TMO = 0, CW_CODE = 1, CW_BAR = 4096;
 
 constexpr int RING_OFF = 0, RING_BYTES = 135168;
@@ -273,8 +294,8 @@
     int vcu, G;
     const float* x; float* out;
     const float *g_attn, *w_in, *g_sb, *g_ret, *w_out, *g_mlp, *w_up, *w_down, *g_fin;
-    bf16 *XN, *WIN, *WOUT, *PROJ, *MIX, *WUP, *HID, *WDOWN;
-    float *SBO, *ROPE, *UT; bf16* ST;
+    bf16 *XN, *WIN, *WOUT, *PROJ, *MIX, *WUP, *HID, *WDOWN, *ATT, *MLP;
+    float *SBO, *ROPE, *UT, *PART1, *PARTSB, *RSTDX; bf16* ST;
 };
 
 __device__ __forceinline__ float wave_sum(float v) {
@@ -282,10 +303,17 @@
     for (int o = 1; o < 64; o <<= 1) v += __shfl_xor(v, o);
     return v;
 }
-__device__ __forceinline__ void p0_transpose_item(const float* W, int K, int N, bf16* WT, LAS float* scr, int item, int lane) {
+__device__ __forceinline__ void p0_transpose_item(const float* W, int K, int N, bf16* WT, LAS float* scr, int item, int lane, const float* gk) {
     const int nblk = N / 32, kb = item / nblk, nb = item % nblk, k0 = 64 * kb, n0 = 32 * nb;
-#pragma unroll 8
-    for (int i = 0; i < 32; ++i) { const int kk = 2 * i + (lane >> 5); scr[kk * 33 + (lane & 31)] = W[(size_t)(k0 + kk) * N + n0 + (lane & 31)]; }
+    float tv[32];
+#pragma unroll
+    for (int i = 0; i < 32; ++i) tv[i] = W[(size_t)(k0 + 2 * i + (lane >> 5)) * N + n0 + (lane & 31)];
+    if (gk) {
+#pragma unroll
+        for (int i = 0; i < 32; ++i) tv[i] *= gk[k0 + 2 * i + (lane >> 5)];
+    }
+#pragma unroll
+    for (int i = 0; i < 32; ++i) scr[(2 * i + (lane >> 5)) * 33 + (lane & 31)] = tv[i];
     LDS_WAIT(); asm volatile("" ::: "memory");
     const int c = lane & 7;
 #pragma unroll
@@ -294,31 +322,70 @@
         *(GAS v4u*)(WT + (size_t)(n0 + n) * K + k0 + 8 * c) = o; }
     LDS_WAIT(); asm volatile("" ::: "memory");
 }
-__device__ __forceinline__ void transpose_matrix(Frame& F, const float* W, int K, int N, bf16* WT) {
+__device__ __forceinline__ void transpose_matrix(Frame& F, const float* W, int K, int N, bf16* WT, const float* gk = nullptr, int gk_rows = 0) {
     LAS float* scr = (LAS float*)(F.lds + RING_OFF + F.wave * 16384);
     const int gw = F.vcu * NWAVES + F.wave, NGW = F.G * NWAVES;
     const int nitems = (K / 64) * (N / 32);
-    for (int it = gw; it < nitems; it += NGW) p0_transpose_item(W, K, N, WT, scr, it, F.lane);
+    for (int it = gw; it < nitems; it += NGW) p0_transpose_item(W, K, N, WT, scr, it, F.lane, (64 * (it / (N / 32)) < gk_rows) ? gk : nullptr);
 }
 template <int NJ, bool OUT_BF16>
-__device__ __forceinline__ void rms_row(const float* xrow, const float* g, void* orow, int lane) {
+__device__ __forceinline__ void rms_row(const float* xrow, const bf16* a1row, const bf16* a2row, const float* g, void* orow, int lane) {
     const GAS f32x4* xr = (const GAS f32x4*)xrow + lane;
     f32x4 v[NJ]; float s = 0.f;
 #pragma unroll
-    for (int j = 0; j < NJ; ++j) { v[j] = xr[64 * j]; s += (v[j].x * v[j].x + v[j].y * v[j].y) + (v[j].z * v[j].z + v[j].w * v[j].w); }
+    for (int j = 0; j < NJ; ++j) v[j] = xr[64 * j];
+    if (a1row) {
+        const GAS v2u* ar = (const GAS v2u*)a1row + lane;
+#pragma unroll
+        for (int j = 0; j < NJ; ++j) { const v2u w = ar[64 * j]; v[j] += (f32x4){bf_lo(w.x), bf_hi(w.x), bf_lo(w.y), bf_hi(w.y)}; }
+    }
+    if (a2row) {
+        const GAS v2u* ar = (const GAS v2u*)a2row + lane;
+#pragma unroll
+        for (int j = 0; j < NJ; ++j) { const v2u w = ar[64 * j]; v[j] += (f32x4){bf_lo(w.x), bf_hi(w.x), bf_lo(w.y), bf_hi(w.y)}; }
+    }
+#pragma unroll
+    for (int j = 0; j < NJ; ++j) s += (v[j].x * v[j].x + v[j].y * v[j].y) + (v[j].z * v[j].z + v[j].w * v[j].w);
     const float rstd = 1.0f / sqrtf(wave_sum(s) * (1.f / (256.f * NJ)) + EPS);
     const GAS f32x4* gr = (const GAS f32x4*)g + lane;
 #pragma unroll
     for (int j = 0; j < NJ; ++j) { const f32x4 gg = gr[64 * j]; const f32x4 y = v[j] * rstd * gg;
         if constexpr (OUT_BF16) { v2u o; o.x = pk2(y.x, y.y); o.y = pk2(y.z, y.w); ((GAS v2u*)orow)[lane + 64 * j] = o; }
         else ((GAS f32x4*)orow)[lane + 64 * j] = y; }
+}
+
+__device__ __forceinline__ void cvt_row_rstd(const float* xrow, bf16* orow, float* rstd_out, int lane) {
+    const GAS f32x4* xr = (const GAS f32x4*)xrow + lane;
+    f32x4 v[16]; float s = 0.f;
+#pragma unroll
+    for (int j = 0; j < 16; ++j) v[j] = xr[64 * j];
+#pragma unroll
+    for (int j = 0; j < 16; ++j) { s += (v[j].x * v[j].x + v[j].y * v[j].y) + (v[j].z * v[j].z + v[j].w * v[j].w);
+        v2u o; o.x = pk2(v[j].x, v[j].y); o.y = pk2(v[j].z, v[j].w); ((GAS v2u*)orow)[lane + 64 * j] = o; }
+    const float rstd = 1.0f / sqrtf(wave_sum(s) * (1.f / 4096.f) + EPS);
+    if (lane == 0) *rstd_out = rstd;
+}
+
+__device__ __forceinline__ void rms_row_bb(const bf16* a1row, const bf16* a2row, const float* g, float* orow, int lane) {
+    const GAS v2u* ar = (const GAS v2u*)a1row + lane; const GAS v2u* br = (const GAS v2u*)a2row + lane;
+    f32x4 v[16]; float s = 0.f;
+#pragma unroll
+    for (int j = 0; j < 16; ++j) { const v2u w = ar[64 * j]; v[j] = (f32x4){bf_lo(w.x), bf_hi(w.x), bf_lo(w.y), bf_hi(w.y)}; }
+#pragma unroll
+    for (int j = 0; j < 16; ++j) { const v2u w = br[64 * j]; v[j] += (f32x4){bf_lo(w.x), bf_hi(w.x), bf_lo(w.y), bf_hi(w.y)}; }
+#pragma unroll
+    for (int j = 0; j < 16; ++j) s += (v[j].x * v[j].x + v[j].y * v[j].y) + (v[j].z * v[j].z + v[j].w * v[j].w);
+    const float rstd = 1.0f / sqrtf(wave_sum(s) * (1.f / 4096.f) + EPS);
+    const GAS f32x4* gr = (const GAS f32x4*)g + lane;
+#pragma unroll
+    for (int j = 0; j < 16; ++j) ((GAS f32x4*)orow)[lane + 64 * j] = v[j] * rstd * gr[64 * j];
 }
 
 __constant__ float c_log2g[8] = { -0.04580368961312479f, -0.02272007650008353f, -0.011315313227834146f, -0.005646563141142063f,
                                   -0.0028205190623786626f, -0.0014095702546713536f, -0.0007046129765893727f, -0.0003522634716290214f };
 struct EpiProj {
     static constexpr bool PERM = true, AFTER_DRAIN = false;
-    bf16* O; const float* rope;
+    bf16* O; const float* rope; const LAS float* tab;
     __device__ __forceinline__ void operator()(const pg8::f32x4 (&acc)[2][2][4][2], const pg8::Unit& u, int wr, int wc, int fr, int fq) const {
         const int kind = u.pn >> 3;
         const int row0 = u.pm * 256 + wr * 64 + fr, col0 = u.pn * 256 + wc * 32 + 8 * fq;
@@ -330,7 +397,7 @@
 #pragma unroll
                 for (int m = 0; m < 4; ++m) {
                     const int row = row0 + ai * 128 + m * 16, pos = row & (T - 1), tl = row & 255;
-                    const float sc = __builtin_amdgcn_exp2f((float)(tl + 1) * L) * mul;
+                    const float sc = __builtin_amdgcn_exp2f((float)(tl + 1) * L) * mul * tab[ai * 128 + wr * 64 + m * 16 + fr];
                     const float* cp = rope + (size_t)pos * 128 + i0; const float* sp = cp + (size_t)T * 128;
                     const f32x4 c0 = *(const f32x4*)cp, c1 = *(const f32x4*)(cp + 4), s0 = *(const f32x4*)sp, s1 = *(const f32x4*)(sp + 4);
                     const f32x4 a0 = acc[ai][0][m][0], a1 = acc[ai][0][m][1], b0 = acc[ai][1][m][0], b1 = acc[ai][1][m][1];
@@ -342,11 +409,11 @@
                     *(v4u*)(rowp + 128) = w2;
                 }
         } else {
-            const float sc = (kind == 0) ? QSCALE : 1.f;
+            const float sc0 = (kind == 0) ? QSCALE : 1.f;
 #pragma unroll
             for (int ai = 0; ai < 2; ++ai)
 #pragma unroll
-                for (int m = 0; m < 4; ++m) { bf16* rowp = O + (size_t)(row0 + ai * 128 + m * 16) * NIN + col0;
+                for (int m = 0; m < 4; ++m) { bf16* rowp = O + (size_t)(row0 + ai * 128 + m * 16) * NIN + col0; const float sc = sc0 * tab[ai * 128 + wr * 64 + m * 16 + fr];
 #pragma unroll
                     for (int bj = 0; bj < 2; ++bj) { f32x4 v0 = acc[ai][bj][m][0] * sc, v1 = acc[ai][bj][m][1] * sc;
                         if (kind == 6) {
@@ -358,22 +425,7 @@
         }
     }
 };
-struct EpiResF32 {
-    static constexpr bool PERM = false, AFTER_DRAIN = false;
-    const float* base; float* out; int ldc;
-    __device__ __forceinline__ void operator()(const pg8::f32x4 (&acc)[2][2][4][2], const pg8::Unit& u, int wr, int wc, int fr, int fq) const {
-        const int row0 = u.pm * 256 + wr * 64 + fr, col0 = u.pn * 256 + wc * 32 + 4 * fq;
-#pragma unroll
-        for (int ai = 0; ai < 2; ++ai)
-#pragma unroll
-            for (int m = 0; m < 4; ++m) { const size_t off = (size_t)(row0 + ai * 128 + m * 16) * ldc + col0;
-#pragma unroll
-                for (int bj = 0; bj < 2; ++bj)
-#pragma unroll
-                    for (int n = 0; n < 2; ++n) { const f32x4 b = *(const f32x4*)(base + off + bj * 128 + n * 16); *(f32x4*)(out + off + bj * 128 + n * 16) = b + acc[ai][bj][m][n]; } }
-    }
-};
-struct EpiRelu2 {
+struct EpiBf16 {
     static constexpr bool PERM = true, AFTER_DRAIN = false;
     bf16* O; int ldc;
     __device__ __forceinline__ void operator()(const pg8::f32x4 (&acc)[2][2][4][2], const pg8::Unit& u, int wr, int wc, int fr, int fq) const {
@@ -383,19 +435,71 @@
 #pragma unroll
             for (int m = 0; m < 4; ++m) { bf16* rowp = O + (size_t)(row0 + ai * 128 + m * 16) * ldc + col0;
 #pragma unroll
-                for (int bj = 0; bj < 2; ++bj) { f32x4 v0 = acc[ai][bj][m][0], v1 = acc[ai][bj][m][1];
-#pragma unroll
-                    for (int j = 0; j < 4; ++j) { const float a = fmaxf(v0[j], 0.f), b = fmaxf(v1[j], 0.f); v0[j] = a * a; v1[j] = b * b; }
+                for (int bj = 0; bj < 2; ++bj) { const f32x4 v0 = acc[ai][bj][m][0], v1 = acc[ai][bj][m][1];
                     v4u w; w.x = pg8::cvt_pk_bf16(v0[0], v0[1]); w.y = pg8::cvt_pk_bf16(v0[2], v0[3]); w.z = pg8::cvt_pk_bf16(v1[0], v1[1]); w.w = pg8::cvt_pk_bf16(v1[2], v1[3]);
                     *(v4u*)(rowp + bj * 128) = w; } }
     }
 };
+struct ScaleRowsAt {
+    static constexpr bool ACTIVE = true;
+    int T0; const LAS float* tab;
+    __device__ __forceinline__ void operator()(int t, pg8::f32x4 (&acc)[2][2][4][2], int wr, int fr) const {
+        if (t != T0) return;
+#pragma unroll
+        for (int ai = 0; ai < 2; ++ai)
+#pragma unroll
+            for (int m = 0; m < 4; ++m) { const float rs = tab[ai * 128 + wr * 64 + m * 16 + fr];
+#pragma unroll
+                for (int bj = 0; bj < 2; ++bj)
+#pragma unroll
+                    for (int n = 0; n < 2; ++n) acc[ai][bj][m][n] = acc[ai][bj][m][n] * rs; }
+    }
+};
+struct EpiX1 {
+    static constexpr bool PERM = true, AFTER_DRAIN = false;
+    const bf16* x; bf16* O; float* part; int ldc;
+    __device__ __forceinline__ void operator()(const pg8::f32x4 (&acc)[2][2][4][2], const pg8::Unit& u, int wr, int wc, int fr, int fq) const {
+        const int row0 = u.pm * 256 + wr * 64 + fr, col0 = u.pn * 256 + wc * 32 + 8 * fq;
+#pragma unroll
+        for (int ai = 0; ai < 2; ++ai)
+#pragma unroll
+            for (int m = 0; m < 4; ++m) { const int row = row0 + ai * 128 + m * 16; const bf16* xr = x + (size_t)row * ldc + col0; bf16* rowp = O + (size_t)row * ldc + col0;
+                float s = 0.f;
+#pragma unroll
+                for (int bj = 0; bj < 2; ++bj) { const v4u xw = *(const v4u*)(xr + bj * 128);
+                    const f32x4 v0 = acc[ai][bj][m][0] + (f32x4){bf_lo(xw.x), bf_hi(xw.x), bf_lo(xw.y), bf_hi(xw.y)}, v1 = acc[ai][bj][m][1] + (f32x4){bf_lo(xw.z), bf_hi(xw.z), bf_lo(xw.w), bf_hi(xw.w)};
+                    s += (v0[0] * v0[0] + v0[1] * v0[1]) + (v0[2] * v0[2] + v0[3] * v0[3]) + (v1[0] * v1[0] + v1[1] * v1[1]) + (v1[2] * v1[2] + v1[3] * v1[3]);
+                    v4u w; w.x = pg8::cvt_pk_bf16(v0[0], v0[1]); w.y = pg8::cvt_pk_bf16(v0[2], v0[3]); w.z = pg8::cvt_pk_bf16(v1[0], v1[1]); w.w = pg8::cvt_pk_bf16(v1[2], v1[3]);
+                    *(v4u*)(rowp + bj * 128) = w; }
+                s += __shfl_xor(s, 16); s += __shfl_xor(s, 32);
+                if (fq == 0) part[(size_t)row * 64 + u.pn * 4 + wc] = s; }
+    }
+};
+struct EpiRelu2S {
+    static constexpr bool PERM = true, AFTER_DRAIN = false;
+    bf16* O; int ldc; const LAS float* tab;
+    __device__ __forceinline__ void operator()(const pg8::f32x4 (&acc)[2][2][4][2], const pg8::Unit& u, int wr, int wc, int fr, int fq) const {
+        const int row0 = u.pm * 256 + wr * 64 + fr, col0 = u.pn * 256 + wc * 32 + 8 * fq;
+#pragma unroll
+        for (int ai = 0; ai < 2; ++ai)
+#pragma unroll
+            for (int m = 0; m < 4; ++m) { bf16* rowp = O + (size_t)(row0 + ai * 128 + m * 16) * ldc + col0; const float rs = tab[ai * 128 + wr * 64 + m * 16 + fr];
+#pragma unroll
+                for (int bj = 0; bj < 2; ++bj) { f32x4 v0 = acc[ai][bj][m][0], v1 = acc[ai][bj][m][1];
+#pragma unroll
+                    for (int j = 0; j < 4; ++j) { const float a = fmaxf(v0[j], 0.f) * rs, b = fmaxf(v1[j], 0.f) * rs; v0[j] = a * a; v1[j] = b * b; }
+                    v4u w; w.x = pg8::cvt_pk_bf16(v0[0], v0[1]); w.y = pg8::cvt_pk_bf16(v0[2], v0[3]); w.z = pg8::cvt_pk_bf16(v1[0], v1[1]); w.w = pg8::cvt_pk_bf16(v1[2], v1[3]);
+                    *(v4u*)(rowp + bj * 128) = w; } }
+    }
+};
 
 __device__ __forceinline__ void p0_prologue(Frame& F) {
-    transpose_matrix(F, F.w_in, D, NIN, F.WIN);
-    transpose_matrix(F, F.w_out, D, D, F.WOUT);
+    transpose_matrix(F, F.w_in, D, NIN, F.WIN, F.g_attn, D);
+    transpose_matrix(F, F.w_out, D, D, F.WOUT, F.g_sb, 2048);
+    transpose_matrix(F, F.w_up, D, FF, F.WUP, F.g_mlp, D);
+    transpose_matrix(F, F.w_down, FF, D, F.WDOWN);
     const int gw = F.vcu * NWAVES + F.wave, NGW = F.G * NWAVES;
-    for (int m = gw; m < M; m += NGW) rms_row<16, true>(F.x + (size_t)m * D, F.g_attn, F.XN + (size_t)m * D, F.lane);
+    for (int m = gw; m < M; m += NGW) cvt_row_rstd(F.x + (size_t)m * D, F.XN + (size_t)m * D, F.RSTDX + m, F.lane);
     for (int e = (F.vcu * NWAVES + F.wave) * 64 + F.lane; e < T * 128; e += NGW * 64) {
         const int pos = e >> 7, i = e & 127;
         const double inv = exp2(-(double)i * 0.10381025296523007);
@@ -404,113 +508,6 @@
         F.ROPE[e] = __builtin_amdgcn_cosf(fr); F.ROPE[(size_t)T * 128 + e] = __builtin_amdgcn_sinf(fr);
     }
 }
-
-__device__ __forceinline__ void sb_naive_phase(Frame& F) {
-    const int gw = F.vcu * NWAVES + F.wave, NGW = F.G * NWAVES;
-    const int lane = F.lane, ql = lane >> 2, part = lane & 3;
-    for (int w = gw; w < 32 * 512; w += NGW) {
-        const int bh = w & 31; const int j = (w >> 5) / 64, g0 = (w >> 5) % 64;
-        const int grp = (j & 1) ? 511 - (g0 + 64 * (j - 1)) : g0 + 64 * j;
-        const int b = bh >> 4, h = bh & 15, t0 = grp * 16, t = t0 + ql;
-        const bf16* base = F.PROJ + (size_t)b * T * NIN + h * SBD + part * 32;
-        float q[32], o[32];
-        { const GAS v4u* qp = (const GAS v4u*)(base + (size_t)t * NIN + C_SBQ);
-#pragma unroll
-          for (int c = 0; c < 4; ++c) { const v4u v = qp[c];
-              q[8 * c + 0] = bf_lo(v.x); q[8 * c + 1] = bf_hi(v.x); q[8 * c + 2] = bf_lo(v.y); q[8 * c + 3] = bf_hi(v.y);
-              q[8 * c + 4] = bf_lo(v.z); q[8 * c + 5] = bf_hi(v.z); q[8 * c + 6] = bf_lo(v.w); q[8 * c + 7] = bf_hi(v.w); } }
-#pragma unroll
-        for (int i = 0; i < 32; ++i) o[i] = 0.f;
-        float R = 1.f;
-        for (int s = t0 + 14; s >= 0; --s) {
-            const GAS v4u* kp = (const GAS v4u*)(base + (size_t)s * NIN + C_SBK);
-            const GAS v4u* vp = (const GAS v4u*)(base + (size_t)s * NIN + C_SBV);
-            v4u kv[4], vv[4];
-#pragma unroll
-            for (int c = 0; c < 4; ++c) { kv[c] = kp[c]; vv[c] = vp[c]; }
-            float dot = 0.f;
-#pragma unroll
-            for (int c = 0; c < 4; ++c) {
-                dot += q[8 * c + 0] * bf_lo(kv[c].x) + q[8 * c + 1] * bf_hi(kv[c].x) + q[8 * c + 2] * bf_lo(kv[c].y) + q[8 * c + 3] * bf_hi(kv[c].y)
-                     + q[8 * c + 4] * bf_lo(kv[c].z) + q[8 * c + 5] * bf_hi(kv[c].z) + q[8 * c + 6] * bf_lo(kv[c].w) + q[8 * c + 7] * bf_hi(kv[c].w); }
-            dot += __shfl_xor(dot, 1); dot += __shfl_xor(dot, 2);
-            const float z2 = fminf(fmaxf(dot, -100.f), 100.f);
-            const float e = __builtin_amdgcn_exp2f(-z2), beta = 1.f / (1.f + e), omb = e * beta;
-            const bool valid = s < t;
-            const float a = valid ? beta * R : 0.f; R = valid ? R * omb : R;
-#pragma unroll
-            for (int c = 0; c < 4; ++c) {
-                o[8 * c + 0] += a * bf_lo(vv[c].x); o[8 * c + 1] += a * bf_hi(vv[c].x); o[8 * c + 2] += a * bf_lo(vv[c].y); o[8 * c + 3] += a * bf_hi(vv[c].y);
-                o[8 * c + 4] += a * bf_lo(vv[c].z); o[8 * c + 5] += a * bf_hi(vv[c].z); o[8 * c + 6] += a * bf_lo(vv[c].w); o[8 * c + 7] += a * bf_hi(vv[c].w); }
-        }
-        GAS f32x4* op = (GAS f32x4*)(F.SBO + (size_t)(b * T + t) * 2048 + h * SBD + part * 32);
-#pragma unroll
-        for (int c = 0; c < 8; ++c) op[c] = (f32x4){o[4 * c], o[4 * c + 1], o[4 * c + 2], o[4 * c + 3]};
-    }
-}
-
-__device__ __forceinline__ void ret_naive_phase(Frame& F) {
-    const int gw = F.vcu * NWAVES + F.wave, NGW = F.G * NWAVES;
-    const int lane = F.lane, ql = lane >> 4, part = lane & 15;
-    for (int w = gw; w < 16 * 2048; w += NGW) {
-        const int bh = w & 15; const int j = (w >> 4) / 128, g0 = (w >> 4) % 128;
-        const int grp = (j & 1) ? 2047 - (g0 + 128 * (j - 1)) : g0 + 128 * j;
-        const int b = bh >> 3, h = bh & 7, t0 = grp * 4, t = t0 + ql;
-        const bf16* base = F.PROJ + (size_t)b * T * NIN + h * RD + part * 16;
-        const float Lc = c_log2g[h] * 256.f;
-        float q[16], o[16];
-        { const GAS v4u* qp = (const GAS v4u*)(base + (size_t)t * NIN + C_RQ);
-#pragma unroll
-          for (int c = 0; c < 2; ++c) { const v4u v = qp[c];
-              q[8 * c + 0] = bf_lo(v.x); q[8 * c + 1] = bf_hi(v.x); q[8 * c + 2] = bf_lo(v.y); q[8 * c + 3] = bf_hi(v.y);
-              q[8 * c + 4] = bf_lo(v.z); q[8 * c + 5] = bf_hi(v.z); q[8 * c + 6] = bf_lo(v.w); q[8 * c + 7] = bf_hi(v.w); } }
-#pragma unroll
-        for (int i = 0; i < 16; ++i) o[i] = 0.f;
-        const int ct = t >> 8;
-        for (int s = t0 + 3; s >= 0; --s) {
-            const GAS v4u* kp = (const GAS v4u*)(base + (size_t)s * NIN + C_RK);
-            const GAS v4u* vp = (const GAS v4u*)(base + (size_t)s * NIN + C_RV);
-            v4u kv[2], vv[2];
-#pragma unroll
-            for (int c = 0; c < 2; ++c) { kv[c] = kp[c]; vv[c] = vp[c]; }
-            float dot = 0.f;
-#pragma unroll
-            for (int c = 0; c < 2; ++c) {
-                dot += q[8 * c + 0] * bf_lo(kv[c].x) + q[8 * c + 1] * bf_hi(kv[c].x) + q[8 * c + 2] * bf_lo(kv[c].y) + q[8 * c + 3] * bf_hi(kv[c].y)
-                     + q[8 * c + 4] * bf_lo(kv[c].z) + q[8 * c + 5] * bf_hi(kv[c].z) + q[8 * c + 6] * bf_lo(kv[c].w) + q[8 * c + 7] * bf_hi(kv[c].w); }
-            dot += __shfl_xor(dot, 1); dot += __shfl_xor(dot, 2); dot += __shfl_xor(dot, 4); dot += __shfl_xor(dot, 8);
-            const float cw = __builtin_amdgcn_exp2f(Lc * (float)(ct - (s >> 8)));
-            const float a = (s <= t) ? dot * cw : 0.f;
-#pragma unroll
-            for (int c = 0; c < 2; ++c) {
-                o[8 * c + 0] += a * bf_lo(vv[c].x); o[8 * c + 1] += a * bf_hi(vv[c].x); o[8 * c + 2] += a * bf_lo(vv[c].y); o[8 * c + 3] += a * bf_hi(vv[c].y);
-                o[8 * c + 4] += a * bf_lo(vv[c].z); o[8 * c + 5] += a * bf_hi(vv[c].z); o[8 * c + 6] += a * bf_lo(vv[c].w); o[8 * c + 7] += a * bf_hi(vv[c].w); }
-        }
-        float s1 = 0.f;
-#pragma unroll
-        for (int i = 0; i < 16; ++i) s1 += o[i];
-        s1 += __shfl_xor(s1, 1); s1 += __shfl_xor(s1, 2); s1 += __shfl_xor(s1, 4); s1 += __shfl_xor(s1, 8);
-        const float mu = s1 * (1.f / 256.f); float s2 = 0.f;
-#pragma unroll
-        for (int i = 0; i < 16; ++i) { o[i] -= mu; s2 += o[i] * o[i]; }
-        s2 += __shfl_xor(s2, 1); s2 += __shfl_xor(s2, 2); s2 += __shfl_xor(s2, 4); s2 += __shfl_xor(s2, 8);
-        const float rstd = 1.0f / sqrtf(s2 * (1.f / 256.f) + EPS);
-        const GAS v4u* gp = (const GAS v4u*)(base + (size_t)t * NIN + C_RG);
-        const float* gn = F.g_ret + h * RD + part * 16;
-        float gt[16];
-#pragma unroll
-        for (int c = 0; c < 2; ++c) { const v4u v = gp[c];
-            gt[8 * c + 0] = bf_lo(v.x); gt[8 * c + 1] = bf_hi(v.x); gt[8 * c + 2] = bf_lo(v.y); gt[8 * c + 3] = bf_hi(v.y);
-            gt[8 * c + 4] = bf_lo(v.z); gt[8 * c + 5] = bf_hi(v.z); gt[8 * c + 6] = bf_lo(v.w); gt[8 * c + 7] = bf_hi(v.w); }
-        float y[16];
-#pragma unroll
-        for (int i = 0; i < 16; ++i) y[i] = o[i] * rstd * gn[i] * gt[i];
-        GAS v4u* mp = (GAS v4u*)(F.MIX + (size_t)(b * T + t) * D + 2048 + h * RD + part * 16);
-#pragma unroll
-        for (int c = 0; c < 2; ++c) { v4u wv; wv.x = pk2(y[8 * c], y[8 * c + 1]); wv.y = pk2(y[8 * c + 2], y[8 * c + 3]); wv.z = pk2(y[8 * c + 4], y[8 * c + 5]); wv.w = pk2(y[8 * c + 6], y[8 * c + 7]); mp[c] = wv; }
-    }
-}
-
 
 namespace sba {
 using bf16x8 = __attribute__((ext_vector_type(8))) short;
@@ -588,54 +585,62 @@
   SBA_PK4(p0, 0, pa0); SBA_PK4(p0, 8, pa1); SBA_PK4(p1, 0, pa2); SBA_PK4(p1, 8, pa3);
 #undef SBA_PK4
 }
-__device__ __forceinline__ void unit(const bf16* __restrict__ Qh, const bf16* __restrict__ Kh, const bf16* __restrict__ Vh, float* __restrict__ Oh, int q0, char* lds) {
-  const int tid = threadIdx.x, wid = tid >> 6, lane = tid & 63, r32 = lane & 31, hi = lane >> 5;
+__device__ __forceinline__ void unit(const bf16* __restrict__ Qh, const bf16* __restrict__ Kh, const bf16* __restrict__ Vh, bf16* __restrict__ Oh, float* __restrict__ Ph, int q0, char* lds) {
+  int tid = threadIdx.x; asm volatile("" : "+v"(tid));
+  const int wid = tid >> 6, lane = tid & 63, r32 = lane & 31, hi = lane >> 5;
   char* V_lds = lds; char* K_lds = lds + 2 * SHM_V;
   volatile int* flags = (volatile int*)(lds + LDSCTL_OFF);
   char* Qs = lds + 2 * SHM_V + 2 * SHM_K + wid * 8192 + lane * 16;
   f32x16 o[4] = {};
   const int qrow0 = q0 + wid * 32;
-  __syncthreads();
+  bf16x8 qv[8];
   { const bf16* Qw = Qh + (size_t)(qrow0 + r32) * LDK + hi * 8;
 #pragma unroll
-    for (int d0 = 0; d0 < 8; ++d0) *reinterpret_cast<bf16x8*>(Qs + d0 * 1024) = *reinterpret_cast<const bf16x8*>(Qw + d0 * 16); }
+    for (int d0 = 0; d0 < 8; ++d0) qv[d0] = *reinterpret_cast<const bf16x8*>(Qw + d0 * 16); }
   const int sr = tid >> 4, sc = (tid & 15) * 8, vst0 = v_st(sr, sc), vst1 = v_st(32 + sr, sc);
   const int vb0 = (int)(uintptr_t)V_lds + v_rd_base(lane);
-  bf16x8 vs0, vs1, ks0, ks1;
-#define SBA_SLOAD(k0) do { vs0 = *reinterpret_cast<const bf16x8*>(&Vh[(size_t)((k0) + sr) * LDK + sc]); vs1 = *reinterpret_cast<const bf16x8*>(&Vh[(size_t)((k0) + 32 + sr) * LDK + sc]); \
-    ks0 = *reinterpret_cast<const bf16x8*>(&Kh[(size_t)((k0) + sr) * LDK + sc]); ks1 = *reinterpret_cast<const bf16x8*>(&Kh[(size_t)((k0) + 32 + sr) * LDK + sc]); } while (0)
-#define SBA_SWRITE(b) do { *(bf16x8*)(V_lds + (b) * SHM_V + vst0) = vs0; *(bf16x8*)(V_lds + (b) * SHM_V + vst1) = vs1; const int kc = sc * 2; \
-    *(bf16x8*)(K_lds + (b) * SHM_K + SBA_KSWZ(sr, kc)) = ks0; *(bf16x8*)(K_lds + (b) * SHM_K + SBA_KSWZ(32 + sr, kc)) = ks1; } while (0)
+  bf16x8 vsA0, vsA1, ksA0, ksA1, vsB0, vsB1, ksB0, ksB1;
+#define SBA_SLOAD(S, k0) do { vs##S##0 = *reinterpret_cast<const bf16x8*>(&Vh[(size_t)((k0) + sr) * LDK + sc]); vs##S##1 = *reinterpret_cast<const bf16x8*>(&Vh[(size_t)((k0) + 32 + sr) * LDK + sc]); \
+    ks##S##0 = *reinterpret_cast<const bf16x8*>(&Kh[(size_t)((k0) + sr) * LDK + sc]); ks##S##1 = *reinterpret_cast<const bf16x8*>(&Kh[(size_t)((k0) + 32 + sr) * LDK + sc]); } while (0)
+#define SBA_SWRITE(S, b) do { *(bf16x8*)(V_lds + (b) * SHM_V + vst0) = vs##S##0; *(bf16x8*)(V_lds + (b) * SHM_V + vst1) = vs##S##1; const int kc = sc * 2; \
+    *(bf16x8*)(K_lds + (b) * SHM_K + SBA_KSWZ(sr, kc)) = ks##S##0; *(bf16x8*)(K_lds + (b) * SHM_K + SBA_KSWZ(32 + sr, kc)) = ks##S##1; } while (0)
+#define SBA_TILE(j, buf) do { const int k0 = (NT - 1 - (j)) * KVBLK; const int lim = qrow0 + r32 - k0; const bool live = __any(R != 0.f); \
+    if (k0 < qrow0 + 32 && live) { f32x16 p0, p1; bf16x8 pa0, pa1, pa2, pa3; \
+      qkt(p0, p1, K_lds + (buf) * SHM_K, Qs, r32, hi); \
+      if (k0 + KVBLK <= qrow0) sb_weights<false>(p0, p1, R, hi, lim); else sb_weights<true>(p0, p1, R, hi, lim); \
+      pack_p(p0, p1, pa0, pa1, pa2, pa3); const int vb = vb0 + (buf) * SHM_V; \
+      pv_one<0>(o[0], vb, pa0, pa1, pa2, pa3); pv_one<1>(o[1], vb, pa0, pa1, pa2, pa3); pv_one<2>(o[2], vb, pa0, pa1, pa2, pa3); pv_one<3>(o[3], vb, pa0, pa1, pa2, pa3); } \
+    { const int al = __any(R != 0.f) ? 1 : 0; if (lane == 0) flags[wid] = al; } } while (0)
+#define SBA_ALIVE(j) ({ int alive_ = 0; _Pragma("unroll") for (int w_ = 0; w_ < 8; ++w_) alive_ |= flags[w_]; flags = (volatile int*)(lds + LDSCTL_OFF + (((j) + 1) & 1) * 32); alive_; })
   const int NT = (q0 + 256) / KVBLK;
   float R = 1.f;
-  SBA_SLOAD((NT - 1) * KVBLK); asm volatile("s_waitcnt vmcnt(0)" ::: "memory"); SBA_SWRITE(0); __syncthreads();
-  for (int j = 0; j < NT; ++j) {
-    const int k0 = (NT - 1 - j) * KVBLK, buf = j & 1;
-    if (j + 1 < NT) SBA_SLOAD(k0 - KVBLK);
-    const int lim = qrow0 + r32 - k0;
-    const bool live = __any(R != 0.f);
-    if (k0 < qrow0 + 32 && live) {
-      f32x16 p0, p1; bf16x8 pa0, pa1, pa2, pa3;
-      qkt(p0, p1, K_lds + buf * SHM_K, Qs, r32, hi);
-      if (k0 + KVBLK <= qrow0) sb_weights<false>(p0, p1, R, hi, lim); else sb_weights<true>(p0, p1, R, hi, lim);
-      pack_p(p0, p1, pa0, pa1, pa2, pa3);
-      const int vb = vb0 + buf * SHM_V;
-      pv_one<0>(o[0], vb, pa0, pa1, pa2, pa3); pv_one<1>(o[1], vb, pa0, pa1, pa2, pa3); pv_one<2>(o[2], vb, pa0, pa1, pa2, pa3); pv_one<3>(o[3], vb, pa0, pa1, pa2, pa3);
-    }
-    { const int al = __any(R != 0.f) ? 1 : 0; if (lane == 0) flags[wid] = al; }
-    if (j + 1 < NT) { asm volatile("s_waitcnt vmcnt(0)" ::: "memory"); SBA_SWRITE(buf ^ 1); }
+  SBA_SLOAD(A, (NT - 1) * KVBLK); SBA_SLOAD(B, (NT - 2) * KVBLK);
+  __syncthreads();
+#pragma unroll
+  for (int d0 = 0; d0 < 8; ++d0) *reinterpret_cast<bf16x8*>(Qs + d0 * 1024) = qv[d0];
+  SBA_SWRITE(A, 0); __syncthreads();
+  for (int j = 0; j < NT; j += 2) {
+    if (j + 2 < NT) SBA_SLOAD(A, (NT - 3 - j) * KVBLK);
+    SBA_TILE(j, 0);
+    SBA_SWRITE(B, 1);
     __syncthreads();
-    int alive = 0;
-#pragma unroll
-    for (int w = 0; w < 8; ++w) alive |= flags[w];
-    if (!alive) break;
-    flags = (volatile int*)(lds + LDSCTL_OFF + ((j + 1) & 1) * 32);
-  }
-  float* Ow = Oh + (size_t)qrow0 * 2048;
+    if (!SBA_ALIVE(j)) break;
+    if (j + 3 < NT) SBA_SLOAD(B, (NT - 4 - j) * KVBLK);
+    SBA_TILE(j + 1, 1);
+    if (j + 2 < NT) SBA_SWRITE(A, 0);
+    __syncthreads();
+    if (!SBA_ALIVE(j + 1)) break;
+  }
+#undef SBA_TILE
+#undef SBA_ALIVE
+  bf16* Ow = Oh + (size_t)qrow0 * D;
 #pragma unroll
   for (int r = 0; r < 16; ++r) { const int orow = crow(r, hi);
-#pragma unroll
-    for (int d0 = 0; d0 < 4; ++d0) Ow[(size_t)orow * 2048 + d0 * 32 + r32] = o[d0][r]; }
+    float s = (o[0][r] * o[0][r] + o[1][r] * o[1][r]) + (o[2][r] * o[2][r] + o[3][r] * o[3][r]);
+#pragma unroll
+    for (int d0 = 0; d0 < 4; ++d0) Ow[(size_t)orow * D + d0 * 32 + r32] = (bf16)f2bf(o[d0][r]);
+    s += __shfl_xor(s, 1); s += __shfl_xor(s, 2); s += __shfl_xor(s, 4); s += __shfl_xor(s, 8); s += __shfl_xor(s, 16);
+    if (r32 == 0) Ph[(size_t)(qrow0 + orow) * 16] = s; }
 #undef SBA_SLOAD
 #undef SBA_SWRITE
 }
@@ -645,9 +650,9 @@
   for (int p = blockIdx.x; p < 512; p += F.G) {
     const int bh = p >> 4, x = p & 15, b = bh >> 4, h = bh & 15;
     const bf16* base = F.PROJ + (size_t)b * T * NIN + h * SBD;
-    float* Oh = F.SBO + (size_t)b * T * 2048 + h * SBD;
-    sba::unit(base + C_SBQ, base + C_SBK, base + C_SBV, Oh, (31 - x) * 256, (char*)F.lds);
-    sba::unit(base + C_SBQ, base + C_SBK, base + C_SBV, Oh, x * 256, (char*)F.lds);
+    bf16* Oh = F.MIX + (size_t)b * T * D + h * SBD; float* Ph = F.PARTSB + (size_t)b * T * 16 + h;
+    sba::unit(base + C_SBQ, base + C_SBK, base + C_SBV, Oh, Ph, (31 - x) * 256, (char*)F.lds);
+    sba::unit(base + C_SBQ, base + C_SBK, base + C_SBV, Oh, Ph, x * 256, (char*)F.lds);
   }
   __syncthreads();
 }
@@ -660,11 +665,13 @@
   const s16x4 l = tr_read<v_rd_off(D0, KS, 0)>(vb), h = tr_read<v_rd_off(D0, KS, 1)>(vb);
   return (bf16x8){l[0], l[1], l[2], l[3], h[0], h[1], h[2], h[3]};
 }
-template <bool VST> __device__ __forceinline__ void stage_tile(const bf16* __restrict__ src, size_t pitch, char* dst, int tid) {
+__device__ __forceinline__ void tile_load(bf16x8 (&v)[4], const bf16* __restrict__ src, size_t pitch, int tid) {
   const int sr = tid >> 4, sc = (tid & 15) * 8;
-  bf16x8 v[4];
 #pragma unroll
   for (int i = 0; i < 4; ++i) v[i] = *reinterpret_cast<const bf16x8*>(src + (size_t)(sr + 32 * (i & 1)) * pitch + (i >> 1) * 128 + sc);
+}
+template <bool VST> __device__ __forceinline__ void tile_write(const bf16x8 (&v)[4], char* dst, int tid) {
+  const int sr = tid >> 4, sc = (tid & 15) * 8;
 #pragma unroll
   for (int i = 0; i < 4; ++i) { const int row = sr + 32 * (i & 1); const int off = VST ? v_st(row, sc) : SBA_KSWZ(row, sc * 2);
     *reinterpret_cast<bf16x8*>(dst + (i >> 1) * IMG + off) = v[i]; }
@@ -679,17 +686,22 @@
   acc[1][2] = __builtin_amdgcn_mfma_f32_32x32x16_bf16(a1, b2, acc[1][2], 0, 0, 0); acc[1][3] = __builtin_amdgcn_mfma_f32_32x32x16_bf16(a1, b3, acc[1][3], 0, 0, 0);
 }
 __device__ __forceinline__ void unitA(const bf16* __restrict__ Kc, const bf16* __restrict__ Vc, float* __restrict__ UT, char* lds) {
-  const int tid = threadIdx.x, wid = tid >> 6, lane = tid & 63, r32 = lane & 31, hi = lane >> 5, wr = wid >> 1, wc = wid & 1;
+  int tid = threadIdx.x; asm volatile("" : "+v"(tid));
+  const int wid = tid >> 6, lane = tid & 63, r32 = lane & 31, hi = lane >> 5, wr = wid >> 1, wc = wid & 1;
   f32x16 acc[2][4] = {};
   const int vbase = (int)(uintptr_t)lds + v_rd_base(lane);
   const int vbK = vbase + wc * IMG;
   const int vbV = vbase + 2 * IMG + (wr >> 1) * IMG + (wr & 1) * 1024;
+  bf16x8 kr[4], vr[4];
+  tile_load(kr, Kc, NIN, tid); tile_load(vr, Vc, NIN, tid);
+  __syncthreads();
+  tile_write<true>(kr, lds, tid); tile_write<true>(vr, lds + 2 * IMG, tid);
+  __syncthreads();
+#pragma unroll
   for (int tt = 0; tt < 4; ++tt) {
-    __syncthreads();
-    stage_tile<true>(Kc + (size_t)tt * 64 * NIN, NIN, lds, tid);
-    stage_tile<true>(Vc + (size_t)tt * 64 * NIN, NIN, lds + 2 * IMG, tid);
-    __syncthreads();
+    if (tt < 3) { tile_load(kr, Kc + (size_t)(tt + 1) * 64 * NIN, NIN, tid); tile_load(vr, Vc + (size_t)(tt + 1) * 64 * NIN, NIN, tid); }
     passA_step<0>(acc, vbV, vbK); passA_step<1>(acc, vbV, vbK); passA_step<2>(acc, vbV, vbK); passA_step<3>(acc, vbV, vbK);
+    if (tt < 3) { __syncthreads(); tile_write<true>(kr, lds, tid); tile_write<true>(vr, lds + 2 * IMG, tid); __syncthreads(); }
   }
 #pragma unroll
   for (int a = 0; a < 2; ++a)
@@ -699,11 +711,13 @@
       for (int r = 0; r < 16; ++r) UT[(size_t)(64 * wr + 32 * a + crow(r, hi)) * 256 + 128 * wc + 32 * bb + r32] = acc[a][bb][r];
 }
 constexpr int KP = 528, KPAD_BYTES = 64 * KP;
-__device__ __forceinline__ void stage_rows(const bf16* __restrict__ src, size_t pitch, char* dst, int tid) {
+__device__ __forceinline__ void rows_load(bf16x8 (&v)[4], const bf16* __restrict__ src, size_t pitch, int tid) {
   const int sr = tid >> 5, sc = (tid & 31) * 8;
-  bf16x8 v[4];
 #pragma unroll
   for (int i = 0; i < 4; ++i) v[i] = *reinterpret_cast<const bf16x8*>(src + (size_t)(sr + 16 * i) * pitch + sc);
+}
+__device__ __forceinline__ void rows_write(const bf16x8 (&v)[4], char* dst, int tid) {
+  const int sr = tid >> 5, sc = (tid & 31) * 8;
 #pragma unroll
   for (int i = 0; i < 4; ++i) *reinterpret_cast<bf16x8*>(dst + (sr + 16 * i) * KP + sc * 2) = v[i];
 }
@@ -715,41 +729,59 @@
     const bf16x8 b1 = *reinterpret_cast<const bf16x8*>(Kl + 32 * KP + ks * 32);
     const bf16x8 q = *reinterpret_cast<const bf16x8*>(Qs + ks * 1024);
     p0 = __builtin_amdgcn_mfma_f32_32x32x16_bf16(b0, q, p0, 0, 0, 0);
-    p1 = __builtin_amdgcn_mfma_f32_32x32x16_bf16(b1, q, p1, 0, 0, 0); }
-}
-template <int I> __device__ __forceinline__ void cross_piece(f32x16& oi, const bf16* __restrict__ ST, char* lds, const char* Sl, const char* Qs, int tid) {
-  __syncthreads();
-  stage_rows(ST + (size_t)(64 * I) * 256, 256, lds + 98304, tid);
-  __syncthreads();
+    p1 = __builtin_amdgcn_mfma_f32_32x32x16_bf16(b1, q, p1, 0, 0, 0);
+    if ((ks & 3) == 3) SBA_SBAR(); }
+}
+__device__ __forceinline__ void cross_mma(f32x16& oi, const char* Sl, const char* Qs) {
 #pragma unroll
   for (int ks = 0; ks < 16; ++ks) {
     const bf16x8 bfr = *reinterpret_cast<const bf16x8*>(Sl + ks * 32);
     const bf16x8 q = *reinterpret_cast<const bf16x8*>(Qs + ks * 1024);
-    oi = __builtin_amdgcn_mfma_f32_32x32x16_bf16(q, bfr, oi, 0, 0, 0); }
-}
+    oi = __builtin_amdgcn_mfma_f32_32x32x16_bf16(q, bfr, oi, 0, 0, 0);
+    if ((ks & 3) == 3) SBA_SBAR(); }
+}
+constexpr int R1_OFF = 65536, R2_OFF = 65536 + KPAD_BYTES;
 __device__ __forceinline__ void unitC(const bf16* __restrict__ Qc, const bf16* __restrict__ Kc, const bf16* __restrict__ Vc, const bf16* __restrict__ Gc, const bf16* __restrict__ ST, bool has_state,
                                       const float* __restrict__ gn, bf16* __restrict__ Mc, int r0, char* lds) {
-  const int tid = threadIdx.x, wid = tid >> 6, lane = tid & 63, r32 = lane & 31, hi = lane >> 5, rg = wid & 3, dh = wid >> 2;
+  int tid = threadIdx.x; asm volatile("" : "+v"(tid));
+  const int wid = tid >> 6, lane = tid & 63, r32 = lane & 31, hi = lane >> 5, rg = wid & 3, dh = wid >> 2;
   f32x16 o[4] = {};
   const int qrow0 = r0 + 32 * rg;
   char* Qs = lds + rg * 16384 + lane * 16;
-  const char* Kl = lds + 98304 + r32 * KP + hi * 16;
-  const char* Sl = lds + 98304 + (dh * 32 + r32) * KP + hi * 16;
+  const char* Kl = lds + R1_OFF + r32 * KP + hi * 16;
+  const char* Sl1 = lds + R1_OFF + (dh * 32 + r32) * KP + hi * 16;
+  const char* Sl2 = lds + R2_OFF + (dh * 32 + r32) * KP + hi * 16;
+  const int vb0 = (int)(uintptr_t)lds + R2_OFF + v_rd_base(lane) + dh * 512;
+  const int ntile = (r0 + 128) / 64;
+  bf16x8 sa[4], sb[4];
+  unsigned offK[4], offS[4], offV[4];
+#pragma unroll
+  for (int i = 0; i < 4; ++i) { offK[i] = (unsigned)(((tid >> 5) + 16 * i) * NIN + (tid & 31) * 8) * 2u; offS[i] = (unsigned)(((tid >> 5) + 16 * i) * 256 + (tid & 31) * 8) * 2u;
+    offV[i] = (unsigned)(((tid >> 4) + 32 * (i & 1)) * NIN + (i >> 1) * 128 + (tid & 15) * 8) * 2u; }
+#define RC_LD(dst, base, off) do { _Pragma("unroll") for (int i_ = 0; i_ < 4; ++i_) dst[i_] = *reinterpret_cast<const bf16x8*>(reinterpret_cast<const char*>(base) + (off)[i_]); } while (0)
+  if (has_state) { RC_LD(sa, ST, offS); RC_LD(sb, ST + (size_t)64 * 256, offS); }
+  else { RC_LD(sa, Kc, offK); RC_LD(sb, Vc, offV); }
+  bf16x8 qv[8];
+  { const bf16* Qw = Qc + (size_t)(qrow0 + r32) * NIN + hi * 8 + dh * 128;
+#pragma unroll
+    for (int k8 = 0; k8 < 8; ++k8) qv[k8] = *reinterpret_cast<const bf16x8*>(Qw + k8 * 16); }
   __syncthreads();
-  { const bf16* Qw = Qc + (size_t)(qrow0 + r32) * NIN + hi * 8;
-#pragma unroll
-    for (int k8 = 0; k8 < 8; ++k8) { const int ks = dh * 8 + k8; *reinterpret_cast<bf16x8*>(Qs + ks * 1024) = *reinterpret_cast<const bf16x8*>(Qw + ks * 16); } }
+#pragma unroll
+  for (int k8 = 0; k8 < 8; ++k8) *reinterpret_cast<bf16x8*>(Qs + (dh * 8 + k8) * 1024) = qv[k8];
+  rows_write(sa, lds + R1_OFF, tid);
+  if (has_state) rows_write(sb, lds + R2_OFF, tid); else tile_write<true>(sb, lds + R2_OFF, tid);
+  __syncthreads();
   if (has_state) {
-    cross_piece<0>(o[0], ST, lds, Sl, Qs, tid); cross_piece<1>(o[1], ST, lds, Sl, Qs, tid); cross_piece<2>(o[2], ST, lds, Sl, Qs, tid); cross_piece<3>(o[3], ST, lds, Sl, Qs, tid);
-  }
-  const int ntile = (r0 + 128) / 64;
-  const int vb0 = (int)(uintptr_t)lds + 65536 + v_rd_base(lane) + dh * 512;
+    RC_LD(sa, ST + (size_t)128 * 256, offS); RC_LD(sb, ST + (size_t)192 * 256, offS);
+    cross_mma(o[0], Sl1, Qs); cross_mma(o[1], Sl2, Qs);
+    __syncthreads(); rows_write(sa, lds + R1_OFF, tid); rows_write(sb, lds + R2_OFF, tid); __syncthreads();
+    RC_LD(sa, Kc, offK); RC_LD(sb, Vc, offV);
+    cross_mma(o[2], Sl1, Qs); cross_mma(o[3], Sl2, Qs);
+    __syncthreads(); rows_write(sa, lds + R1_OFF, tid); tile_write<true>(sb, lds + R2_OFF, tid); __syncthreads();
+  }
   for (int kt = 0; kt < ntile; ++kt) {
     const int k0 = kt * 64;
-    __syncthreads();
-    stage_rows(Kc + (size_t)k0 * NIN, NIN, lds + 98304, tid);
-    stage_tile<true>(Vc + (size_t)k0 * NIN, NIN, lds + 65536, tid);
-    __syncthreads();
+    if (kt + 1 < ntile) { RC_LD(sa, Kc + (size_t)(k0 + 64) * NIN, offK); RC_LD(sb, Vc + (size_t)(k0 + 64) * NIN, offV); }
     if (k0 <= qrow0 + 31) {
       f32x16 p0, p1; bf16x8 pa0, pa1, pa2, pa3;
       qkt256(p0, p1, Kl, Qs);
@@ -762,16 +794,21 @@
       sba::pv_one<0>(o[0], vb0, pa0, pa1, pa2, pa3); sba::pv_one<2>(o[1], vb0, pa0, pa1, pa2, pa3);
       sba::pv_one<0>(o[2], vb0 + IMG, pa0, pa1, pa2, pa3); sba::pv_one<2>(o[3], vb0 + IMG, pa0, pa1, pa2, pa3);
     }
-  }
-  __syncthreads();
+    __syncthreads();
+    if (kt + 1 < ntile) { rows_write(sa, lds + R1_OFF, tid); tile_write<true>(sb, lds + R2_OFF, tid); __syncthreads(); }
+  }
+  int le = lane; asm volatile("" : "+v"(le));
+  v2u gwv[16];
+#pragma unroll
+  for (int rr = 0; rr < 16; ++rr) gwv[rr] = *(const v2u*)(Gc + (size_t)(r0 + wid * 16 + rr) * NIN + le * 4);
+  const f32x4 gg = *(const f32x4*)(gn + le * 4);
   float* Ol = (float*)lds;
 #pragma unroll
   for (int i = 0; i < 4; ++i)
 #pragma unroll
     for (int r = 0; r < 16; ++r) Ol[(32 * rg + crow(r, hi)) * 256 + (2 * i + dh) * 32 + r32] = o[i][r];
   __syncthreads();
-  int le = lane; asm volatile("" : "+v"(le));
-  const f32x4 gg = *(const f32x4*)(gn + le * 4);
+#pragma unroll
   for (int rr = 0; rr < 16; ++rr) {
     const int row = wid * 16 + rr;
     const f32x4 v = *(const f32x4*)(Ol + row * 256 + le * 4);
@@ -779,11 +816,12 @@
     const f32x4 d = v - mu;
     const float var = wave_sum((d.x * d.x + d.y * d.y) + (d.z * d.z + d.w * d.w)) * (1.f / 256.f);
     const float rstd = 1.0f / sqrtf(var + EPS);
-    const v2u gw = *(const v2u*)(Gc + (size_t)(r0 + row) * NIN + le * 4);
+    const v2u gw = gwv[rr];
     const f32x4 y = d * rstd * gg * (f32x4){bf_lo(gw.x), bf_hi(gw.x), bf_lo(gw.y), bf_hi(gw.y)};
     v2u ow; ow.x = pk2(y.x, y.y); ow.y = pk2(y.z, y.w);
     *(v2u*)(Mc + (size_t)(r0 + row) * D + le * 4) = ow;
   }
+#undef RC_LD
 }
 }
 
@@ -802,13 +840,15 @@
     const float gC = __builtin_amdgcn_exp2f(c_log2g[h] * 256.f);
     const float* up = F.UT + (size_t)bh * 32 * 65536 + q * 4;
     bf16* sp = F.ST + (size_t)bh * 32 * 65536 + q * 4;
+    f32x4 uv[31];
+#pragma unroll
+    for (int c = 0; c < 31; ++c) uv[c] = *(const GAS f32x4*)(up + (size_t)c * 65536);
     f32x4 s = (f32x4){0.f, 0.f, 0.f, 0.f};
-#pragma unroll 8
+#pragma unroll
     for (int c = 0; c < 32; ++c) {
       v2u w; w.x = pk2(s.x, s.y); w.y = pk2(s.z, s.w);
       *(GAS v2u*)(sp + (size_t)c * 65536) = w;
-      const f32x4 u = *(const GAS f32x4*)(up + (size_t)c * 65536);
-      s = (s + u) * gC;
+      if (c < 31) s = (s + uv[c]) * gC;
     }
   }
 }
@@ -838,8 +878,8 @@
     F.x = args.in[0]; F.g_attn = args.in[1]; F.w_in = args.in[2]; F.g_sb = args.in[3]; F.g_ret = args.in[4]; F.w_out = args.in[5];
     F.g_mlp = args.in[6]; F.w_up = args.in[7]; F.w_down = args.in[8]; F.g_fin = args.in[9]; F.out = args.out;
     F.XN = (bf16*)(ws + WS_XN); F.WIN = (bf16*)(ws + WS_WIN); F.WOUT = (bf16*)(ws + WS_WOUT); F.PROJ = (bf16*)(ws + WS_PROJ); F.MIX = (bf16*)(ws + WS_MIX);
-    F.WUP = (bf16*)(ws + WS_WUP); F.HID = (bf16*)(ws + WS_HID); F.WDOWN = (bf16*)(ws + WS_WDOWN);
-    F.SBO = (float*)(ws + WS_XN); F.ROPE = (float*)(ws + WS_ROPE); F.UT = (float*)(ws + WS_XN); F.ST = (bf16*)(ws + WS_STATE);
+    F.WUP = (bf16*)args.out; F.HID = (bf16*)(ws + WS_HID); F.WDOWN = (bf16*)args.out + (size_t)FF * D;
+    F.SBO = (float*)(ws + WS_XN); F.ROPE = (float*)(ws + WS_ROPE); F.UT = (float*)(ws + WS_WIN); F.ST = (bf16*)(ws + WS_STATE); F.ATT = (bf16*)(ws + WS_ATT); F.MLP = (bf16*)(ws + WS_MLP); F.PART1 = (float*)(ws + WS_PART1); F.PARTSB = (float*)(ws + WS_PART1 + 4 * MiB); F.RSTDX = (float*)(ws + WS_PART1 + 5 * MiB);
     for (int u = F.tid; u < (LDS_BYTES - LDSCTL_OFF) / 4; u += NWAVES * 64) ((LAS unsigned*)(F.lds + LDSCTL_OFF))[u] = 0u;
     __syncthreads();
     XcdBarrier bar; bar.bar = (unsigned*)(F.ctl + CW_BAR); bar.x = 0; bar.st = nullptr;
@@ -853,44 +893,61 @@
 
     if (IN(0)) { p0_prologue(F); if (BOTH(0)) GRID_BAR(0); }
     if (IN(1)) {
-        pg8::Gemm g{F.XN, F.WIN, M, NIN, D}; pg8::StaticOrder S; S.init(M, NIN, F.G, (int)blockIdx.x);
-        EpiProj E{F.PROJ, F.ROPE};
-        pg8::gemm_phase<EpiProj, pg8::StaticOrder, true, true>(F.lds + RING_OFF, g, S, E);
+        pg8::Gemm g{F.XN, F.WIN, M, NIN, D}; pg8::StaticOrder S; S.init(M, NIN, F.G, (int)blockIdx.x, WGM_P1);
+        LAS float* tabx = (LAS float*)(F.lds + LDSCTL_OFF + 1024);
+        { pg8::Unit u0, ui_; bool okpm = S.next(0, u0); for (int i = 1; S.next(i, ui_); ++i) okpm = okpm && (ui_.pm == u0.pm);
+          if (F.tid < 256) tabx[F.tid] = okpm ? F.RSTDX[(size_t)u0.pm * 256 + F.tid] : __builtin_nanf("");
+          __syncthreads(); }
+        EpiProj E{F.PROJ, F.ROPE, tabx};
+        pg8::gemm_phase<EpiProj, pg8::StaticOrder, GEMM_ALIGN, GEMM_SP2>(F.lds + RING_OFF, g, S, E);
         if (BOTH(1)) GRID_BAR(1);
     }
     if (IN(2)) { ret_passA_phase(F); if (BOTH(2)) GRID_BAR(2); }
     if (IN(3)) { ret_scan_phase(F); if (BOTH(3)) GRID_BAR(3); }
     if (IN(4)) { sb_fast_phase(F); ret_passC_phase(F); if (BOTH(4)) GRID_BAR(4); }
-    if (IN(5)) {
-        for (int m = gw; m < M; m += NGW) rms_row<8, true>(F.SBO + (size_t)m * 2048, F.g_sb, F.MIX + (size_t)m * D, F.lane);
-        if (BOTH(5)) GRID_BAR(5);
-    }
+    if (IN(5)) { }
     if (IN(6)) {
-        pg8::Gemm g{F.MIX, F.WOUT, M, D, D}; pg8::StaticOrder S; S.init(M, D, F.G, (int)blockIdx.x);
-        EpiResF32 E{F.x, F.out, D};
-        pg8::gemm_phase<EpiResF32, pg8::StaticOrder, true, true>(F.lds + RING_OFF, g, S, E);
+        pg8::Gemm g{F.MIX, F.WOUT, M, D, D}; pg8::StaticOrder S; S.init(M, D, F.G, (int)blockIdx.x, WGM_P6);
+        EpiX1 E{F.XN, F.ATT, F.PART1, D};
+        LAS float* tabsb = (LAS float*)(F.lds + LDSCTL_OFF + 3072);
+        { pg8::Unit u0, ui_; bool okpm = S.next(0, u0); for (int i = 1; S.next(i, ui_); ++i) okpm = okpm && (ui_.pm == u0.pm);
+          const int row = F.tid >> 1, half = F.tid & 1;
+          const GAS f32x4* pp = (const GAS f32x4*)(F.PARTSB + ((size_t)u0.pm * 256 + row) * 16 + half * 8);
+          const f32x4 t0 = pp[0], t1 = pp[1]; float s = ((t0.x + t0.y) + (t0.z + t0.w)) + ((t1.x + t1.y) + (t1.z + t1.w));
+          s += __shfl_xor(s, 1);
+          if (half == 0) tabsb[row] = okpm ? 1.0f / sqrtf(s * (1.f / 2048.f) + EPS) : __builtin_nanf("");
+          __syncthreads(); }
+        ScaleRowsAt KH{2048 / 64, tabsb};
+        pg8::gemm_phase<EpiX1, pg8::StaticOrder, GEMM_ALIGN, GEMM_SP2, ScaleRowsAt>(F.lds + RING_OFF, g, S, E, KH);
         if (BOTH(6)) GRID_BAR(6);
     }
-    if (IN(7)) {
-        for (int m = gw; m < M; m += NGW) rms_row<16, true>(F.out + (size_t)m * D, F.g_mlp, F.XN + (size_t)m * D, F.lane);
-        transpose_matrix(F, F.w_up, D, FF, F.WUP);
-        transpose_matrix(F, F.w_down, FF, D, F.WDOWN);
-        if (BOTH(7)) GRID_BAR(7);
-    }
+    if (IN(7)) { }
     if (IN(8)) {
-        pg8::Gemm g{F.XN, F.WUP, M, FF, D}; pg8::StaticOrder S; S.init(M, FF, F.G, (int)blockIdx.x);
-        EpiRelu2 E{F.HID, FF};
-        pg8::gemm_phase<EpiRelu2, pg8::StaticOrder, true, true>(F.lds + RING_OFF, g, S, E);
+        pg8::Gemm g{F.ATT, F.WUP, M, FF, D}; pg8::StaticOrder S; S.init(M, FF, F.G, (int)blockIdx.x, WGM_P8);
+        LAS float* tab = (LAS float*)(F.lds + LDSCTL_OFF + 2048);
+        { pg8::Unit u0, ui_; bool okpm = S.next(0, u0); for (int i = 1; S.next(i, ui_); ++i) okpm = okpm && (ui_.pm == u0.pm);
+          const int row = F.tid >> 1, half = F.tid & 1;
+          const GAS f32x4* pp = (const GAS f32x4*)(F.PART1 + ((size_t)u0.pm * 256 + row) * 64 + half * 32);
+          float s = 0.f;
+#pragma unroll
+          for (int j = 0; j < 8; ++j) { const f32x4 t = pp[j]; s += (t.x + t.y) + (t.z + t.w); }
+          s += __shfl_xor(s, 1);
+          if (half == 0) tab[row] = okpm ? 1.0f / sqrtf(s * (1.f / 4096.f) + EPS) : __builtin_nanf("");
+          __syncthreads(); }
+        EpiRelu2S E{F.HID, FF, tab};
+        pg8::gemm_phase<EpiRelu2S, pg8::StaticOrder, GEMM_ALIGN, GEMM_SP2>(F.lds + RING_OFF, g, S, E);
         if (BOTH(8)) GRID_BAR(8);
     }
-    if (IN(9)) {
-        pg8::Gemm g{F.HID, F.WDOWN, M, D, FF}; pg8::StaticOrder S; S.init(M, D, F.G, (int)blockIdx.x);
-        EpiResF32 E{F.out, F.out, D};
-        pg8::gemm_phase<EpiResF32, pg8::StaticOrder, true, true>(F.lds + RING_OFF, g, S, E);
-        if (BOTH(9)) GRID_BAR(9);
-    }
+    if (IN(9)) { }
     if (IN(10)) {
-        for (int m = gw; m < M; m += NGW) rms_row<16, false>(F.out + (size_t)m * D, F.g_fin, F.out + (size_t)m * D, F.lane);
+        pg8::Gemm g{F.HID, F.WDOWN, M, D, FF}; pg8::StaticOrder S; S.init(M, D, F.G, (int)blockIdx.x, WGM_P9);
+        EpiBf16 E{F.MLP, D};
+        pg8::gemm_phase<EpiBf16, pg8::StaticOrder, GEMM_ALIGN, GEMM_SP2>(F.lds + RING_OFF, g, S, E);
+        if (BOTH(10)) GRID_BAR(10);
+    }
+    if (IN(11)) {
+        for (int m = gw; m < M; m += NGW) rms_row_bb(F.ATT + (size_t)m * D, F.MLP + (size_t)m * D, F.g_fin, F.out + (size_t)m * D, F.lane);
+
     }
 #undef IN
 #undef BOTH
```

New measurement: 6.045 ms, median of 3. 1.04x faster.
